# Optimization experiments

Measured on AMD Instinct MI355X. Metric: run time of the kernel, lower is better.

Reference implementation:

```python
"""Hybrid bidirectional encoder trunk (DEPTH layers) applied to two request groups with the same weights.

Inputs:
  x_prompt (BATCH, SEQ, D_MODEL), x_sample (DEC_BATCH, DEC_SEQ, D_MODEL)
  p_prompt (DEPTH, BATCH, SEQ, PLE_DIM), p_sample (DEPTH, DEC_BATCH, DEC_SEQ, PLE_DIM)
  weights stacked over a leading DEPTH axis.
Outputs: (y_prompt (BATCH, SEQ, D_MODEL), y_sample (DEC_BATCH, DEC_SEQ, D_MODEL)).

Each layer: pre-RMSNorm -> one combined input projection whose columns are split into three
parallel head groups (A: dilated sliding-window softmax attention, B: bidirectional GLA,
C: bidirectional multi-scale retention) -> concat -> one output projection -> residual;
pre-RMSNorm squared-ReLU MLP -> residual; gated per-layer input embedding -> residual.
"""
import jax, jax.numpy as jnp
from jax import lax

D_MODEL = 1024
BATCH = 2
SEQ = 16384
DEPTH = 2
DEC_BATCH = 32
DEC_SEQ = 2048

HEAD_DIM = 64
A_HEADS = 8
A_WIDTH = A_HEADS * HEAD_DIM
A_PATTERNS = ((128, 1), (512, 4), (2048, 16))
ROPE_THETA = 500000.0
ROPE_DIM = HEAD_DIM // 4
B_HEADS = 4
B_KDIM = 32
B_VDIM = 64
B_QK = B_HEADS * B_KDIM
B_WIDTH = B_HEADS * B_VDIM
B_GATE_RANK = 16
B_GATE_TAU = 16.0
B_CHUNK = 64
C_HEADS = 4
C_DIM = 64
C_WIDTH = C_HEADS * C_DIM
C_CHUNK = 128
RET_THETA = 10000.0
IN_SPLITS = (A_WIDTH, A_WIDTH, A_WIDTH,
             B_QK, B_QK, B_WIDTH, B_WIDTH, 2 * B_GATE_RANK,
             C_WIDTH, C_WIDTH, C_WIDTH, C_WIDTH)
N_IN = 3 * A_WIDTH + 2 * B_QK + 2 * B_WIDTH + 2 * B_GATE_RANK + 4 * C_WIDTH
MIX_WIDTH = A_WIDTH + B_WIDTH + C_WIDTH
D_FF = 4 * D_MODEL
PLE_DIM = 256
EPS = 1e-6
NEG = -1e30


def rmsnorm(x, g):
    xf = x.astype(jnp.float32)
    y = xf * lax.rsqrt(jnp.mean(xf * xf, axis=-1, keepdims=True) + EPS)
    return (y * g.astype(jnp.float32)).astype(x.dtype)


def head_rmsnorm(x, g):
    b, s, h, d = x.shape
    return rmsnorm(x, g.reshape(h, d)).reshape(b, s, h * d)


def rotary(x, pos, rot_dim, theta):
    half = rot_dim // 2
    inv_freq = 1.0 / (theta ** (jnp.arange(half, dtype=jnp.float32) * (2.0 / rot_dim)))
    ang = pos[:, None] * inv_freq[None, :]
    cos = jnp.cos(ang)[None, :, None, :]
    sin = jnp.sin(ang)[None, :, None, :]
    x1 = x[..., :half]
    x2 = x[..., half:rot_dim]
    return jnp.concatenate([x1 * cos - x2 * sin, x2 * cos + x1 * sin, x[..., rot_dim:]], axis=-1)


def banded_attention(q, k, v, radius):
    n, L, h, d = q.shape
    w = radius
    nb = -(-L // w)
    lp = nb * w
    qb = jnp.pad(q, ((0, 0), (0, lp - L), (0, 0), (0, 0))).reshape(n, nb, w, h, d)

    def windows(t):
        tb = jnp.pad(t, ((0, 0), (w, lp - L + w), (0, 0), (0, 0))).reshape(n, nb + 2, w, h, d)
        return jnp.concatenate([tb[:, :-2], tb[:, 1:-1], tb[:, 2:]], axis=2)

    kw = windows(k)
    vw = windows(v)
    qpos = jnp.arange(nb)[:, None] * w + jnp.arange(w)[None, :]
    kpos = jnp.arange(nb)[:, None] * w - w + jnp.arange(3 * w)[None, :]
    rel = qpos[:, :, None] - kpos[:, None, :]
    mask = (jnp.abs(rel) <= radius) & (kpos[:, None, :] >= 0) & (kpos[:, None, :] < L)
    s = jnp.einsum('nbqhd,nbkhd->nbhqk', qb, kw)
    s = jnp.where(mask[None, :, None], s, NEG)
    m = jnp.max(s, axis=-1, keepdims=True)
    p = jnp.exp(s - m)
    den = jnp.sum(p, axis=-1, keepdims=True)
    o = jnp.einsum('nbhqk,nbkhd->nbqhd', p, vw) / jnp.swapaxes(den, 2, 3)
    lse = jnp.swapaxes((m + jnp.log(den))[..., 0], 2, 3)
    return o.reshape(n, lp, h, d)[:, :L], lse.reshape(n, lp, h)[:, :L]


def dilated_attention(q, k, v):
    b, s, h, d = q.shape
    outs = []
    lses = []
    for window, dil in A_PATTERNS:
        radius = window // (2 * dil)
        n_sub = s // dil

        def to_res(t):
            return t.reshape(b, n_sub, dil, h, d).transpose(0, 2, 1, 3, 4).reshape(b * dil, n_sub, h, d)

        o, lse = banded_attention(to_res(q), to_res(k), to_res(v), radius)
        outs.append(o.reshape(b, dil, n_sub, h, d).transpose(0, 2, 1, 3, 4).reshape(b, s, h, d))
        lses.append(lse.reshape(b, dil, n_sub, h).transpose(0, 2, 1, 3).reshape(b, s, h))
    wts = jax.nn.softmax(jnp.stack(lses), axis=0)
    return jnp.einsum('gbsh,gbshd->bshd', wts, jnp.stack(outs))


def gla_chunked(q, k, v, log_a, strict):
    bn, s, h, kd = q.shape
    vd = v.shape[-1]
    c = B_CHUNK
    nc = s // c

    def chunks(t):
        return t.reshape(bn, nc, c, h, t.shape[-1]).transpose(1, 0, 3, 2, 4)

    qc, kc, vc = chunks(q), chunks(k), chunks(v)
    bc = jnp.cumsum(chunks(log_a), axis=3)
    idx = jnp.arange(c)
    mask = (idx[None, :] < idx[:, None]) if strict else (idx[None, :] <= idx[:, None])

    def step(state, inp):
        qt, kt, vt, bt = inp
        inter = jnp.einsum('bhtk,bhkv->bhtv', qt * jnp.exp(bt), state)
        diff = bt[:, :, :, None, :] - bt[:, :, None, :, :]
        decay = jnp.exp(jnp.where(mask[:, :, None], diff, NEG))
        att = jnp.einsum('bhtk,bhsk,bhtsk->bhts', qt, kt, decay)
        intra = jnp.einsum('bhts,bhsv->bhtv', att, vt)
        blast = bt[:, :, -1:, :]
        new_state = jnp.exp(blast[:, :, 0, :])[..., None] * state + jnp.einsum(
            'bhsk,bhsv->bhkv', kt * jnp.exp(blast - bt), vt)
        return new_state, inter + intra

    _, o = lax.scan(step, jnp.zeros((bn, h, kd, vd), jnp.float32), (qc, kc, vc, bc))
    return o.transpose(1, 0, 3, 2, 4).reshape(bn, s, h, vd)


def retention_chunked(q, k, v, log_gamma, strict):
    bn, s, h, d = q.shape
    c = C_CHUNK
    nc = s // c
    qc = q.reshape(bn, nc, c, h, d)
    kc = k.reshape(bn, nc, c, h, d)
    vc = v.reshape(bn, nc, c, h, d)
    idx = jnp.arange(c, dtype=jnp.float32)
    rel = idx[:, None] - idx[None, :]
    mask = (rel > 0) if strict else (rel >= 0)
    dmat = jnp.where(mask[None], jnp.exp(jnp.where(mask, rel, 0.0)[None] * log_gamma[:, None, None]), 0.0)
    scores = jnp.einsum('bnthd,bnshd->bnhts', qc, kc) * dmat[None, None]
    intra = jnp.einsum('bnhts,bnshe->bnthe', scores, vc)
    kdec = jnp.exp((c - 1.0 - idx)[None, :] * log_gamma[:, None])
    chunk_kv = jnp.einsum('bnshd,bnshe,hs->nbhde', kc, vc, kdec)
    chunk_decay = jnp.exp(c * log_gamma)[None, :, None, None]

    def step(r, kv):
        return chunk_decay * r + kv, r

    _, r_prev = lax.scan(step, jnp.zeros((bn, h, d, d), jnp.float32), chunk_kv)
    qdec = jnp.exp((idx + 1.0)[None, :] * log_gamma[:, None])
    inter = jnp.einsum('bnthd,nbhde,ht->bnthe', qc, r_prev, qdec)
    return (intra + inter).reshape(bn, s, h, d)


def rev(t):
    return t[:, ::-1]


def trunk_layer(h, ple, ln_mix, w_in, attn_q_norm, attn_k_norm, gla_gate_up, gla_gate_bias,
                gla_out_norm, ret_decay_raw, ret_out_norm, w_out, ln_mlp, w_mlp_in, w_mlp_out,
                ln_pe, w_pe_gate, w_pe_proj):
    bn, s, _ = h.shape
    dt = h.dtype
    f32 = jnp.float32
    u = rmsnorm(h, ln_mix)
    z = (u @ w_in).astype(f32)
    points = []
    acc = 0
    for width in IN_SPLITS[:-1]:
        acc += width
        points.append(acc)
    aq, ak, av, bq, bk, bv, br, bg, cq, ck, cv, cg = jnp.split(z, points, axis=-1)
    pos = jnp.arange(s, dtype=f32)

    aq = rotary(rmsnorm(aq.reshape(bn, s, A_HEADS, HEAD_DIM), attn_q_norm), pos, ROPE_DIM, ROPE_THETA) * (HEAD_DIM ** -0.5)
    ak = rotary(rmsnorm(ak.reshape(bn, s, A_HEADS, HEAD_DIM), attn_k_norm), pos, ROPE_DIM, ROPE_THETA)
    av = av.reshape(bn, s, A_HEADS, HEAD_DIM)
    o_a = dilated_attention(aq, ak, av).reshape(bn, s, A_WIDTH)

    bq = bq.reshape(bn, s, B_HEADS, B_KDIM) * (B_KDIM ** -0.5)
    bk = bk.reshape(bn, s, B_HEADS, B_KDIM)
    bv = bv.reshape(bn, s, B_HEADS, B_VDIM)
    glr = bg.reshape(bn, s, 2, B_GATE_RANK)
    gate_logits = jnp.einsum('bsjr,jrk->jbsk', glr, gla_gate_up.astype(f32)) + gla_gate_bias.astype(f32)[:, None, None, :]
    log_a = (jax.nn.log_sigmoid(gate_logits) / B_GATE_TAU).reshape(2, bn, s, B_HEADS, B_KDIM)
    o_bf = gla_chunked(bq, bk, bv, log_a[0], False)
    o_bb = rev(gla_chunked(rev(bq), rev(bk), rev(bv), rev(log_a[1]), True))
    o_b = head_rmsnorm(o_bf + o_bb, gla_out_norm) * jax.nn.silu(br)

    cq = rotary(cq.reshape(bn, s, C_HEADS, C_DIM), pos, C_DIM, RET_THETA)
    ck = rotary(ck.reshape(bn, s, C_HEADS, C_DIM), pos, C_DIM, RET_THETA) * (C_DIM ** -0.5)
    cv = cv.reshape(bn, s, C_HEADS, C_DIM)
    log_gamma = jax.nn.log_sigmoid(ret_decay_raw.astype(f32))
    o_cf = retention_chunked(cq, ck, cv, log_gamma[0], False)
    o_cb = rev(retention_chunked(rev(cq), rev(ck), rev(cv), log_gamma[1], True))
    o_c = head_rmsnorm(o_cf + o_cb, ret_out_norm) * jax.nn.silu(cg)

    mix = jnp.concatenate([o_a, o_b, o_c], axis=-1).astype(dt)
    h = h + mix @ w_out

    m = rmsnorm(h, ln_mlp)
    h = h + jnp.square(jax.nn.relu(m @ w_mlp_in)) @ w_mlp_out

    gate = jax.nn.sigmoid(rmsnorm(h, ln_pe) @ w_pe_gate)
    return h + gate * (ple @ w_pe_proj)


def run_trunk(x, p, ln_mix, w_in, attn_q_norm, attn_k_norm, gla_gate_up, gla_gate_bias,
              gla_out_norm, ret_decay_raw, ret_out_norm, w_out, ln_mlp, w_mlp_in, w_mlp_out,
              ln_pe, w_pe_gate, w_pe_proj):
    h = x
    for i in range(DEPTH):
        h = trunk_layer(h, p[i], ln_mix[i], w_in[i], attn_q_norm[i], attn_k_norm[i],
                        gla_gate_up[i], gla_gate_bias[i], gla_out_norm[i], ret_decay_raw[i],
                        ret_out_norm[i], w_out[i], ln_mlp[i], w_mlp_in[i], w_mlp_out[i],
                        ln_pe[i], w_pe_gate[i], w_pe_proj[i])
    return h


def setup_inputs(seed: int = 0) -> dict:
    key = jax.random.key(seed)
    ks = jax.random.split(key, 24)
    f32 = jnp.float32

    def nrm(k, shape, scale):
        return jax.random.normal(k, shape, f32) * scale

    ret_base = jnp.log(2.0 ** (5.0 + jnp.arange(C_HEADS, dtype=f32)) - 1.0)
    return {
        'x_prompt': nrm(ks[0], (BATCH, SEQ, D_MODEL), 1.0),
        'x_sample': nrm(ks[1], (DEC_BATCH, DEC_SEQ, D_MODEL), 1.0),
        'p_prompt': nrm(ks[2], (DEPTH, BATCH, SEQ, PLE_DIM), 1.0),
        'p_sample': nrm(ks[3], (DEPTH, DEC_BATCH, DEC_SEQ, PLE_DIM), 1.0),
        'ln_mix': 1.0 + nrm(ks[4], (DEPTH, D_MODEL), 0.02),
        'w_in': nrm(ks[5], (DEPTH, D_MODEL, N_IN), D_MODEL ** -0.5),
        'attn_q_norm': 1.0 + nrm(ks[6], (DEPTH, HEAD_DIM), 0.02),
        'attn_k_norm': 1.0 + nrm(ks[7], (DEPTH, HEAD_DIM), 0.02),
        'gla_gate_up': nrm(ks[8], (DEPTH, 2, B_GATE_RANK, B_QK), B_GATE_RANK ** -0.5),
        'gla_gate_bias': nrm(ks[9], (DEPTH, 2, B_QK), 0.1),
        'gla_out_norm': 1.0 + nrm(ks[10], (DEPTH, B_WIDTH), 0.02),
        'ret_decay_raw': ret_base[None, None, :] + nrm(ks[11], (DEPTH, 2, C_HEADS), 0.1),
        'ret_out_norm': 1.0 + nrm(ks[12], (DEPTH, C_WIDTH), 0.02),
        'w_out': nrm(ks[13], (DEPTH, MIX_WIDTH, D_MODEL), MIX_WIDTH ** -0.5),
        'ln_mlp': 1.0 + nrm(ks[14], (DEPTH, D_MODEL), 0.02),
        'w_mlp_in': nrm(ks[15], (DEPTH, D_MODEL, D_FF), D_MODEL ** -0.5),
        'w_mlp_out': nrm(ks[16], (DEPTH, D_FF, D_MODEL), D_FF ** -0.5),
        'ln_pe': 1.0 + nrm(ks[17], (DEPTH, D_MODEL), 0.02),
        'w_pe_gate': nrm(ks[18], (DEPTH, D_MODEL, D_MODEL), D_MODEL ** -0.5),
        'w_pe_proj': nrm(ks[19], (DEPTH, PLE_DIM, D_MODEL), PLE_DIM ** -0.5),
    }


def reference(x_prompt, x_sample, p_prompt, p_sample, ln_mix, w_in, attn_q_norm, attn_k_norm,
              gla_gate_up, gla_gate_bias, gla_out_norm, ret_decay_raw, ret_out_norm, w_out,
              ln_mlp, w_mlp_in, w_mlp_out, ln_pe, w_pe_gate, w_pe_proj):
    y_prompt = run_trunk(x_prompt, p_prompt, ln_mix, w_in, attn_q_norm, attn_k_norm,
                         gla_gate_up, gla_gate_bias, gla_out_norm, ret_decay_raw, ret_out_norm,
                         w_out, ln_mlp, w_mlp_in, w_mlp_out, ln_pe, w_pe_gate, w_pe_proj)
    y_sample = run_trunk(x_sample, p_sample, ln_mix, w_in, attn_q_norm, attn_k_norm,
                         gla_gate_up, gla_gate_bias, gla_out_norm, ret_decay_raw, ret_out_norm,
                         w_out, ln_mlp, w_mlp_in, w_mlp_out, ln_pe, w_pe_gate, w_pe_proj)
    return (y_prompt, y_sample)
```

## Files before the change

### kernel.hip

```cpp
#include <hip/hip_runtime.h>
#include <hip/hip_cooperative_groups.h>
#include <cstdio>
#include <cstdint>
namespace cg = cooperative_groups;

typedef unsigned short bf16_t;
typedef short bf16x8 __attribute__((ext_vector_type(8)));
typedef float f32x4 __attribute__((ext_vector_type(4)));
typedef unsigned u32x4 __attribute__((ext_vector_type(4)));
typedef unsigned u32x2 __attribute__((ext_vector_type(2)));

constexpr int D = 1024, MG = 32768, NGROUPS = 3, NLAYER = 2;
constexpr int ZW = 3584, DFF = 4096, PLE = 256, NIN = 3360;
constexpr int NTHR = 512;
constexpr int NCH = MG / 64;
constexpr int NCR = MG / 128;
constexpr float EPS = 1e-6f;
constexpr int ZC_AQ = 0, ZC_AK = 512, ZC_AV = 1024, ZC_BQ = 1536, ZC_BK = 1664, ZC_BV = 1792, ZC_BR = 2048,
              ZC_GF = 2304, ZC_GB = 2432, ZC_CQ = 2560, ZC_CK = 2816, ZC_CV = 3072, ZC_CG = 3328;
constexpr size_t WO_IN = 0, WO_OUT = WO_IN + (size_t)ZW * D, WO_MI = WO_OUT + (size_t)D * D, WO_MO = WO_MI + (size_t)DFF * D,
                 WO_PG = WO_MO + (size_t)D * DFF, WO_PP = WO_PG + (size_t)D * D, W_LAYER = WO_PP + (size_t)D * PLE;
constexpr size_t WS_WT = 0;
constexpr size_t WS_TAB = WS_WT + W_LAYER * 2 * NLAYER;
constexpr size_t WS_HB = WS_TAB + (size_t)16384 * 40 * 2 * 4;
constexpr size_t WS_HB1 = WS_HB + (size_t)MG * D * 2;
constexpr size_t WS_SSQ = WS_HB1 + (size_t)MG * D * 2;
constexpr size_t WS_Z = WS_SSQ + (size_t)3 * MG * 16 * 4;
constexpr size_t WS_MIX = WS_Z + (size_t)MG * ZW * 2;
constexpr size_t WS_HID = WS_MIX + (size_t)MG * D * 2;
constexpr size_t WS_PB = WS_HID + (size_t)MG * DFF * 2;
constexpr size_t WS_PLE = WS_PB + (size_t)MG * D * 2;
constexpr size_t WS_GS = WS_PLE + (size_t)NLAYER * MG * PLE * 2;
constexpr size_t WS_GD = WS_GS + (size_t)2 * NCH * 4 * 2048 * 4;
constexpr size_t WS_RS = WS_GD + (size_t)2 * NCH * 4 * 32 * 4;
constexpr size_t WS_BAR = WS_RS + (size_t)2 * NCR * 4 * 4096 * 4;
constexpr size_t WS_END = WS_BAR + 16384;

constexpr int LDS_BYTES = 139264;

extern __shared__ __attribute__((aligned(16))) unsigned char g_lds[];

struct Params {
    const float* x_prompt; const float* x_sample; const float* p_prompt; const float* p_sample;
    const float* ln_mix; const float* w_in; const float* attn_q_norm; const float* attn_k_norm;
    const float* gla_gate_up; const float* gla_gate_bias; const float* gla_out_norm; const float* ret_decay_raw;
    const float* ret_out_norm; const float* w_out; const float* ln_mlp; const float* w_mlp_in; const float* w_mlp_out;
    const float* ln_pe; const float* w_pe_gate; const float* w_pe_proj;
    float* out; unsigned char* ws;
};

typedef float f32x2_t __attribute__((ext_vector_type(2)));
typedef __bf16 bf16x2_t __attribute__((ext_vector_type(2)));
__device__ __forceinline__ unsigned cvt_pk_bf16(float lo, float hi) { const f32x2_t v = {lo, hi}; return __builtin_bit_cast(unsigned, __builtin_convertvector(v, bf16x2_t)); }
__device__ __forceinline__ float bf2f(unsigned short b) { return __uint_as_float(((unsigned)b) << 16); }
__device__ __forceinline__ float bflo(unsigned w) { return __uint_as_float(w << 16); }
__device__ __forceinline__ float bfhi(unsigned w) { return __uint_as_float(w & 0xffff0000u); }
__device__ __forceinline__ bf16x8 pack8(const float (&v)[8]) {
    u32x4 w; w.x = cvt_pk_bf16(v[0], v[1]); w.y = cvt_pk_bf16(v[2], v[3]); w.z = cvt_pk_bf16(v[4], v[5]); w.w = cvt_pk_bf16(v[6], v[7]);
    return __builtin_bit_cast(bf16x8, w);
}
__device__ __forceinline__ void unpack8(bf16x8 b, float (&v)[8]) {
    u32x4 w = __builtin_bit_cast(u32x4, b);
    v[0] = bflo(w.x); v[1] = bfhi(w.x); v[2] = bflo(w.y); v[3] = bfhi(w.y); v[4] = bflo(w.z); v[5] = bfhi(w.z); v[6] = bflo(w.w); v[7] = bfhi(w.w);
}
typedef short v4i16_t __attribute__((ext_vector_type(4)));
__device__ __forceinline__ bf16x8 gather8(const bf16_t* tile  , int stride, int qi) {
    const bf16_t* p = tile + (qi >> 2) * stride + 4 * (qi & 3);
    const v4i16_t lo = __builtin_amdgcn_ds_read_tr16_b64_v4i16((__attribute__((address_space(3))) v4i16_t*)p);
    const v4i16_t hi = __builtin_amdgcn_ds_read_tr16_b64_v4i16((__attribute__((address_space(3))) v4i16_t*)(p + 4 * stride));
    bf16x8 r; r[0] = lo[0]; r[1] = lo[1]; r[2] = lo[2]; r[3] = lo[3]; r[4] = hi[0]; r[5] = hi[1]; r[6] = hi[2]; r[7] = hi[3];
    return r;
}
__device__ __forceinline__ bf16x8 ld8f_pack(const float* p) {
    f32x4 a = *(const f32x4*)p, b = *(const f32x4*)(p + 4);
    u32x4 w; w.x = cvt_pk_bf16(a.x, a.y); w.y = cvt_pk_bf16(a.z, a.w); w.z = cvt_pk_bf16(b.x, b.y); w.w = cvt_pk_bf16(b.z, b.w);
    return __builtin_bit_cast(bf16x8, w);
}
__device__ __forceinline__ int opaque_tid() { int t = threadIdx.x; asm volatile("" : "+v"(t)); return t; }
#define LDS_FENCE() asm volatile("s_waitcnt lgkmcnt(0)" ::: "memory")
#define MFMA16(a, b, c) __builtin_amdgcn_mfma_f32_16x16x32_bf16((a), (b), (c), 0, 0, 0)

constexpr int BM = 256, BK = 64, HALF = 128, HT = HALF * BK;
__device__ __forceinline__ int lds_byte(int r, int c) {
    int st = (r >> 4) * 2 + (c >> 5), rr = r & 15, cc = c & 31, ob = rr * 64 + cc * 2;
    return st * 1024 + (ob ^ (((ob >> 9) & 1) << 5));
}
__device__ __forceinline__ void stage_rc(int b, int& R, int& C) {
    int st = b / 1024, sb = b % 1024, swz = sb ^ (((sb >> 9) & 1) << 5);
    R = (st >> 1) * 16 + swz / 64; C = (st & 1) * 32 + (swz % 64) / 2;
}
__device__ __forceinline__ bool tile_of(int L, int nM, int nN, int& pm, int& pn) {
    const int nwg = nM * nN; if (L >= nwg) return false;
    int wgid = L; { const int q = nwg / 8, r = nwg % 8, xcd = wgid % 8, off = wgid / 8; wgid = (xcd < r ? xcd * (q + 1) : r * (q + 1) + (xcd - r) * q) + off; }
    const int nig = 8 * nN, gid = wgid / nig, fm = gid * 8, gsz = (nM - fm) < 8 ? (nM - fm) : 8;
    pm = fm + ((wgid % nig) % gsz); pn = (wgid % nig) / gsz; return true;
}

template <class Epi>
__device__ __forceinline__ void gemm_tile(const bf16_t* __restrict__ A, int lda, const bf16_t* __restrict__ Bt, int ldb, int K, int brow, int bcol, const Epi& epi) {
    const int tid = opaque_tid();
    bf16_t* shm = (bf16_t*)g_lds;
#define SA(b, h) (shm + ((b) * 2 + (h)) * HT)
#define SB(b, h) (shm + (4 + (b) * 2 + (h)) * HT)
#define STAGE(P, BASE, LD, br, kt) do { const int _so = ((br) * (LD) + (kt) * BK) * 2; \
    for (int _i = 0; _i < 2; ++_i) { \
      __builtin_amdgcn_raw_ptr_buffer_load_lds(((&(LD) == &lda) ? rsA : rsB), (__attribute__((address_space(3))) void*)((char*)(P) + wid * 1024 + _i * 8192), 16, \
          ((&(LD) == &lda) ? offA[_i] : offB[_i]), _so, 0, 0); } } while (0)
#define LDA(dst, b, h) for (int m = 0; m < 4; ++m) for (int k = 0; k < 2; ++k) \
    dst[m][k] = *reinterpret_cast<const bf16x8*>((char*)SA(b, h) + lds_byte(wr * 64 + m * 16 + fr, k * 32 + fq * 8))
#define LDB(dst, b, h) for (int n = 0; n < 2; ++n) for (int k = 0; k < 2; ++k) \
    dst[n][k] = *reinterpret_cast<const bf16x8*>((char*)SB(b, h) + lds_byte(wc * 32 + n * 16 + fr, k * 32 + fq * 8))
#define MMA(ai, bj, At, Bt_) do { __builtin_amdgcn_s_setprio(1); \
    for (int m = 0; m < 4; ++m) for (int n = 0; n < 2; ++n) for (int k = 0; k < 2; ++k) \
      acc[ai][bj][m][n] = __builtin_amdgcn_mfma_f32_16x16x32_bf16(At[m][k], Bt_[n][k], acc[ai][bj][m][n], 0, 0, 0); \
    __builtin_amdgcn_s_setprio(0); } while (0)
#define WAIT_V(n) asm volatile("s_waitcnt vmcnt(" #n ")" ::: "memory")
#define WAIT_L(n) asm volatile("s_waitcnt lgkmcnt(" #n ")" ::: "memory")
#define BAR __builtin_amdgcn_s_barrier()
#define SCHED __builtin_amdgcn_sched_barrier(0)
    const int wid = __builtin_amdgcn_readfirstlane(tid >> 6), lane = tid & 63, wr = wid >> 2, wc = wid & 3, fr = lane & 15, fq = lane >> 4;
    f32x4 acc[2][2][4][2] = {};
    bf16x8 At[4][2], B0[2][2], B1[2][2];
    const int nt = K / BK;
    const __amdgpu_buffer_rsrc_t rsA = __builtin_amdgcn_make_buffer_rsrc((void*)A, (short)0, 0x7ffffff0, 0x00020000);
    const __amdgpu_buffer_rsrc_t rsB = __builtin_amdgcn_make_buffer_rsrc((void*)Bt, (short)0, 0x7ffffff0, 0x00020000);
    unsigned offA[2], offB[2];
    for (int _i = 0; _i < 2; ++_i) { int _r, _c; stage_rc(tid * 16 + _i * 8192, _r, _c); offA[_i] = (unsigned)(_r * lda + _c) * 2u; offB[_i] = (unsigned)(_r * ldb + _c) * 2u; }
    STAGE(SB(0, 0), Bt, ldb, bcol, 0); STAGE(SA(0, 0), A, lda, brow, 0);
    STAGE(SB(0, 1), Bt, ldb, bcol + HALF, 0); STAGE(SA(0, 1), A, lda, brow + HALF, 0);
    if (wr == 1) BAR;
    WAIT_V(4); BAR;
    STAGE(SB(1, 0), Bt, ldb, bcol, 1); STAGE(SA(1, 0), A, lda, brow, 1); STAGE(SB(1, 1), Bt, ldb, bcol + HALF, 1);
    WAIT_V(6); BAR;
#pragma unroll 1
    for (int t = 0; t < nt - 2; t += 2) {
        LDB(B0, 0, 0); SCHED; LDA(At, 0, 0); STAGE(SA(1, 1), A, lda, brow + HALF, t + 1);
        WAIT_L(8); BAR; WAIT_L(0); MMA(0, 0, At, B0); BAR; SCHED;
        LDB(B1, 0, 1); STAGE(SB(0, 0), Bt, ldb, bcol, t + 2);
        BAR; WAIT_L(0); MMA(0, 1, At, B1); BAR;
        LDA(At, 0, 1); STAGE(SA(0, 0), A, lda, brow, t + 2);
        BAR; WAIT_L(0); MMA(1, 0, At, B0); BAR; SCHED;
        STAGE(SB(0, 1), Bt, ldb, bcol + HALF, t + 2);
        WAIT_V(6); BAR; MMA(1, 1, At, B1); BAR;
        LDB(B0, 1, 0); SCHED; LDA(At, 1, 0); STAGE(SA(0, 1), A, lda, brow + HALF, t + 2);
        WAIT_L(8); BAR; WAIT_L(0); MMA(0, 0, At, B0); BAR; SCHED;
        LDB(B1, 1, 1); STAGE(SB(1, 0), Bt, ldb, bcol, t + 3);
        BAR; WAIT_L(0); MMA(0, 1, At, B1); BAR;
        LDA(At, 1, 1); STAGE(SA(1, 0), A, lda, brow, t + 3);
        BAR; WAIT_L(0); MMA(1, 0, At, B0); BAR; SCHED;
        STAGE(SB(1, 1), Bt, ldb, bcol + HALF, t + 3);
        WAIT_V(6); BAR; MMA(1, 1, At, B1); BAR;
    }
    { LDB(B0, 0, 0); LDA(At, 0, 0); STAGE(SA(1, 1), A, lda, brow + HALF, nt - 1);
      BAR; WAIT_L(0); MMA(0, 0, At, B0); BAR;
      LDB(B1, 0, 1); BAR; WAIT_L(0); MMA(0, 1, At, B1); BAR;
      LDA(At, 0, 1); WAIT_V(4); BAR; WAIT_L(0); MMA(1, 0, At, B0); MMA(1, 1, At, B1); BAR; }
    { LDB(B0, 1, 0); LDA(At, 1, 0); WAIT_V(2); BAR; WAIT_L(0); MMA(0, 0, At, B0); BAR;
      LDB(B1, 1, 1); WAIT_V(0); BAR; WAIT_L(0); MMA(0, 1, At, B1); BAR;
      LDA(At, 1, 1); BAR; WAIT_L(0); MMA(1, 0, At, B0); MMA(1, 1, At, B1); BAR; }
    if (wr == 0) BAR;
    float* ep = (float*)g_lds;
    __syncthreads();
#pragma unroll
    for (int ai = 0; ai < 2; ++ai) {
        if (ai) __syncthreads();
#pragma unroll
        for (int bj = 0; bj < 2; ++bj)
#pragma unroll
            for (int m = 0; m < 4; ++m)
#pragma unroll
                for (int n = 0; n < 2; ++n)
#pragma unroll
                    for (int j = 0; j < 4; ++j)
                        ep[(wr * 64 + m * 16 + fq * 4 + j) * 260 + bj * HALF + wc * 32 + n * 16 + fr] = acc[ai][bj][m][n][j];
        __syncthreads();
        int lane_e = tid & 63; asm volatile("" : "+v"(lane_e));
        const int row0 = brow + ai * HALF + wid * 16;
        const float rsv = epi.begin(row0, lane_e);
#pragma unroll 4
        for (int i = 0; i < 16; ++i) {
            const f32x4 v = *(const f32x4*)(ep + (wid * 16 + i) * 260 + 4 * lane_e);
            epi.row(v, row0 + i, bcol + 4 * lane_e, lane_e, __shfl(rsv, 4 * i));
        }
    }
    __syncthreads();
#undef SA
#undef SB
#undef STAGE
#undef LDA
#undef LDB
#undef MMA
}

template <class Epi>
__device__ __forceinline__ void gemm_phase(const bf16_t* A, int lda, const bf16_t* Bt, int ldb, int M, int N, int K, const Epi& epi) {
    const int nM = M / BM, nN = N / BM;
    for (int i = 0;; ++i) {
        int pm, pn; if (!tile_of(i * (int)gridDim.x + (int)blockIdx.x, nM, nN, pm, pn)) break;
        gemm_tile(A, lda, Bt, ldb, K, pm * BM, pn * BM, epi);
    }
}

__device__ __forceinline__ float rstd16(const float* ssq, int row0, int lane) {
    const f32x4 q = *(const f32x4*)(ssq + (size_t)(row0 + (lane >> 2)) * 16 + 4 * (lane & 3));
    float s = (q.x + q.y) + (q.z + q.w); s += __shfl_xor(s, 1); s += __shfl_xor(s, 2);
    return rsqrtf(s * (1.0f / D) + EPS);
}
__device__ __forceinline__ float seg_sum16(float s) { s += __shfl_xor(s, 1); s += __shfl_xor(s, 2); s += __shfl_xor(s, 4); s += __shfl_xor(s, 8); return s; }
__device__ __forceinline__ void st4_bf16(bf16_t* d, float a, float b, float c, float e) { u32x2 w; w.x = cvt_pk_bf16(a, b); w.y = cvt_pk_bf16(c, e); *(u32x2*)d = w; }

struct EpiIn {
    bf16_t* Z; const float* ssq; const float* qn; const float* kn; const float* gbias; const float* tab; int smask;
    __device__ __forceinline__ float begin(int row0, int lane) const { return rstd16(ssq, row0, lane); }
    __device__ __forceinline__ void row(f32x4 v, int row, int col, int lane, float rstd) const {
        const int pos = row & smask, c = col & 63, sl = lane & 15;
        bf16_t* dst = Z + (size_t)row * ZW + col;
        if (col < ZC_AV) {
            const bool isq = col < ZC_AK;
            const f32x4 gn = *(const f32x4*)((isq ? qn : kn) + c);
            const float ss = seg_sum16((v.x * v.x + v.y * v.y) + (v.z * v.z + v.w * v.w));
            const float r = rsqrtf(ss * rstd * rstd * (1.0f / 64) + EPS) * rstd * (isq ? 0.125f : 1.0f);
            v.x *= r * gn.x; v.y *= r * gn.y; v.z *= r * gn.z; v.w *= r * gn.w;
            f32x4 pv; pv.x = __shfl_xor(v.x, 2); pv.y = __shfl_xor(v.y, 2); pv.z = __shfl_xor(v.z, 2); pv.w = __shfl_xor(v.w, 2);
            if (sl < 4) {
                const float* cs = tab + (size_t)pos * 80 + 2 * (c & 7);
                const f32x4 t0 = *(const f32x4*)cs, t1 = *(const f32x4*)(cs + 4);
                if (sl < 2) { v.x = v.x * t0.x - pv.x * t0.y; v.y = v.y * t0.z - pv.y * t0.w; v.z = v.z * t1.x - pv.z * t1.y; v.w = v.w * t1.z - pv.w * t1.w; }
                else        { v.x = v.x * t0.x + pv.x * t0.y; v.y = v.y * t0.z + pv.y * t0.w; v.z = v.z * t1.x + pv.z * t1.y; v.w = v.w * t1.z + pv.w * t1.w; }
            }
            st4_bf16(dst, v.x, v.y, v.z, v.w);
        } else if (col >= ZC_GF && col < ZC_CQ) {
            const f32x4 bb = *(const f32x4*)(gbias + (col - ZC_GF));
            float x[4] = {v.x * rstd + bb.x, v.y * rstd + bb.y, v.z * rstd + bb.z, v.w * rstd + bb.w}; unsigned short hb[4];
#pragma unroll
            for (int i = 0; i < 4; ++i) { const float ls = fminf(x[i], 0.f) - __logf(1.0f + __expf(-fabsf(x[i]))); const _Float16 hv = (_Float16)(ls * 0.0625f); hb[i] = __builtin_bit_cast(unsigned short, hv); }
            u32x2 w; w.x = hb[0] | ((unsigned)hb[1] << 16); w.y = hb[2] | ((unsigned)hb[3] << 16);
            *(u32x2*)dst = w;
        } else if (col >= ZC_CQ && col < ZC_CV) {
            const float sc = rstd * ((col >= ZC_CK) ? 0.125f : 1.0f);
            v.x *= sc; v.y *= sc; v.z *= sc; v.w *= sc;
            f32x4 pv; pv.x = __shfl_xor(v.x, 8); pv.y = __shfl_xor(v.y, 8); pv.z = __shfl_xor(v.z, 8); pv.w = __shfl_xor(v.w, 8);
            const float* cs = tab + (size_t)pos * 80 + 16 + 2 * (c & 31);
            const f32x4 t0 = *(const f32x4*)cs, t1 = *(const f32x4*)(cs + 4);
            if (sl < 8) { v.x = v.x * t0.x - pv.x * t0.y; v.y = v.y * t0.z - pv.y * t0.w; v.z = v.z * t1.x - pv.z * t1.y; v.w = v.w * t1.z - pv.w * t1.w; }
            else        { v.x = v.x * t0.x + pv.x * t0.y; v.y = v.y * t0.z + pv.y * t0.w; v.z = v.z * t1.x + pv.z * t1.y; v.w = v.w * t1.z + pv.w * t1.w; }
            st4_bf16(dst, v.x, v.y, v.z, v.w);
        } else {
            const float sc = rstd * ((col >= ZC_BQ && col < ZC_BK) ? 0.17677669529663687f : 1.0f);
            st4_bf16(dst, v.x * sc, v.y * sc, v.z * sc, v.w * sc);
        }
    }
};

struct EpiRes {
    const bf16_t* HBin; bf16_t* HBout; float* ssq;
    __device__ __forceinline__ float begin(int, int) const { return 0.f; }
    __device__ __forceinline__ void row(f32x4 v, int row, int col, int lane, float) const {
        const u32x2 hw = *(const u32x2*)(HBin + (size_t)row * D + col);
        f32x4 h = {bflo(hw.x) + v.x, bfhi(hw.x) + v.y, bflo(hw.y) + v.z, bfhi(hw.y) + v.w};
        u32x2 w; w.x = cvt_pk_bf16(h.x, h.y); w.y = cvt_pk_bf16(h.z, h.w);
        *(u32x2*)(HBout + (size_t)row * D + col) = w;
        h.x = bflo(w.x); h.y = bfhi(w.x); h.z = bflo(w.y); h.w = bfhi(w.y);
        const float ss = seg_sum16((h.x * h.x + h.y * h.y) + (h.z * h.z + h.w * h.w));
        if ((lane & 15) == 0) ssq[(size_t)row * 16 + (col >> 6)] = ss;
    }
};

struct EpiMlpIn {
    bf16_t* HID; const float* ssq;
    __device__ __forceinline__ float begin(int row0, int lane) const { return rstd16(ssq, row0, lane); }
    __device__ __forceinline__ void row(f32x4 v, int row, int col, int, float rstd) const {
        const float a = fmaxf(v.x * rstd, 0.f), b = fmaxf(v.y * rstd, 0.f), c = fmaxf(v.z * rstd, 0.f), e = fmaxf(v.w * rstd, 0.f);
        st4_bf16(HID + (size_t)row * DFF + col, a * a, b * b, c * c, e * e);
    }
};

struct EpiPlain {
    bf16_t* O; int ldo;
    __device__ __forceinline__ float begin(int, int) const { return 0.f; }
    __device__ __forceinline__ void row(f32x4 v, int row, int col, int, float) const { st4_bf16(O + (size_t)row * ldo + col, v.x, v.y, v.z, v.w); }
};

struct EpiPeGate {
    float* Hout; const bf16_t* HBin; bf16_t* HBout; float* ssq_out; const float* ssq_in; const bf16_t* PB; int write_f32;
    __device__ __forceinline__ float begin(int row0, int lane) const { return rstd16(ssq_in, row0, lane); }
    __device__ __forceinline__ void row(f32x4 v, int row, int col, int lane, float rstd) const {
        const u32x2 pw = *(const u32x2*)(PB + (size_t)row * D + col);
        const u32x2 hw = *(const u32x2*)(HBin + (size_t)row * D + col);
        f32x4 h;
        h.x = bflo(hw.x) + bflo(pw.x) / (1.0f + __expf(-v.x * rstd)); h.y = bfhi(hw.x) + bfhi(pw.x) / (1.0f + __expf(-v.y * rstd));
        h.z = bflo(hw.y) + bflo(pw.y) / (1.0f + __expf(-v.z * rstd)); h.w = bfhi(hw.y) + bfhi(pw.y) / (1.0f + __expf(-v.w * rstd));
        if (write_f32) *(f32x4*)(Hout + (size_t)row * D + col) = h;
        u32x2 w; w.x = cvt_pk_bf16(h.x, h.y); w.y = cvt_pk_bf16(h.z, h.w);
        *(u32x2*)(HBout + (size_t)row * D + col) = w;
        h.x = bflo(w.x); h.y = bfhi(w.x); h.z = bflo(w.y); h.w = bfhi(w.y);
        const float ss = seg_sum16((h.x * h.x + h.y * h.y) + (h.z * h.z + h.w * h.w));
        if ((lane & 15) == 0) ssq_out[(size_t)row * 16 + (col >> 6)] = ss;
    }
};

template <class F>
__device__ __forceinline__ void transpose_item(bf16_t* Wt, int K, int k0, int n0, const F& src) {
    const int tid = opaque_tid();
    float* tile = (float*)g_lds;
#pragma unroll
    for (int i = 0; i < 8; ++i) { const int kk = (tid >> 6) + 8 * i, nn = tid & 63; tile[kk * 65 + nn] = src(k0 + kk, n0 + nn); }
    __syncthreads();
    { const int nn = tid >> 3, kc = tid & 7; float t[8];
#pragma unroll
      for (int j = 0; j < 8; ++j) t[j] = tile[(8 * kc + j) * 65 + nn];
      *(bf16x8*)(Wt + (size_t)(n0 + nn) * K + k0 + 8 * kc) = pack8(t); }
    __syncthreads();
}

__device__ __forceinline__ void phase_weights(const Params& p) {
    bf16_t* WT = (bf16_t*)(p.ws + WS_WT);
    constexpr int I_IN = 16 * (ZW / 64), I_OUT = 16 * 16, I_MI = 16 * 64, I_MO = 64 * 16, I_PG = 16 * 16, I_PP = 4 * 16;
    constexpr int I_L = I_IN + I_OUT + I_MI + I_MO + I_PG + I_PP;
    for (int it = blockIdx.x; it < NLAYER * I_L; it += gridDim.x) {
        const int l = it / I_L; int r = it % I_L;
        bf16_t* W = WT + (size_t)l * W_LAYER;
        if (r < I_IN) {
            const int kb = r / (ZW / 64), nb = r % (ZW / 64);
            const float* w = p.w_in + (size_t)l * D * NIN; const float* g = p.ln_mix + l * D; const float* gu = p.gla_gate_up + (size_t)l * 2 * 16 * 128;
            transpose_item(W + WO_IN, D, kb * 64, nb * 64, [&](int k, int c) -> float {
                float v;
                if (c < ZC_GF) v = w[(size_t)k * NIN + c];
                else if (c < ZC_CQ) { const int j = (c - ZC_GF) >> 7, kk = (c - ZC_GF) & 127; float s = 0.f;
                    for (int rr = 0; rr < 16; ++rr) s += w[(size_t)k * NIN + 2304 + 16 * j + rr] * gu[(j * 16 + rr) * 128 + kk];
                    v = s; }
                else v = w[(size_t)k * NIN + (c - 224)];
                return v * g[k]; });
            continue; }
        r -= I_IN;
        if (r < I_OUT) { const float* w = p.w_out + (size_t)l * D * D;
            transpose_item(W + WO_OUT, D, (r / 16) * 64, (r % 16) * 64, [&](int k, int c) -> float { return w[(size_t)k * D + c]; }); continue; }
        r -= I_OUT;
        if (r < I_MI) { const float* w = p.w_mlp_in + (size_t)l * D * DFF; const float* g = p.ln_mlp + l * D;
            transpose_item(W + WO_MI, D, (r / 64) * 64, (r % 64) * 64, [&](int k, int c) -> float { return w[(size_t)k * DFF + c] * g[k]; }); continue; }
        r -= I_MI;
        if (r < I_MO) { const float* w = p.w_mlp_out + (size_t)l * DFF * D;
            transpose_item(W + WO_MO, DFF, (r / 16) * 64, (r % 16) * 64, [&](int k, int c) -> float { return w[(size_t)k * D + c]; }); continue; }
        r -= I_MO;
        if (r < I_PG) { const float* w = p.w_pe_gate + (size_t)l * D * D; const float* g = p.ln_pe + l * D;
            transpose_item(W + WO_PG, D, (r / 16) * 64, (r % 16) * 64, [&](int k, int c) -> float { return w[(size_t)k * D + c] * g[k]; }); continue; }
        r -= I_PG;
        { const float* w = p.w_pe_proj + (size_t)l * PLE * D;
            transpose_item(W + WO_PP, PLE, (r / 16) * 64, (r % 16) * 64, [&](int k, int c) -> float { return w[(size_t)k * D + c]; }); }
    }
    float* tab = (float*)(p.ws + WS_TAB);
    for (int e = blockIdx.x * NTHR + threadIdx.x; e < 16384 * 40; e += gridDim.x * NTHR) {
        const int pos = e / 40, i = e % 40;
        const double invf = (i < 8) ? exp(-(double)i * (log(500000.0) / 8.0)) : exp(-(double)(i - 8) * (log(10000.0) / 32.0));
        double ang = (double)pos * invf; ang -= 6.283185307179586476925 * floor(ang * 0.15915494309189533577);
        tab[2 * e] = (float)cos(ang); tab[2 * e + 1] = (float)sin(ang);
    }
}

__device__ __forceinline__ void phase_init(const Params& p, int g) {
    const int tid = opaque_tid();
    const float* x = (g == 0) ? p.x_prompt : p.x_sample + (size_t)(g - 1) * MG * D;
    bf16_t* HB = (bf16_t*)(p.ws + WS_HB); float* ssq = (float*)(p.ws + WS_SSQ);
    const int lane = tid & 63, gw = blockIdx.x * 8 + (tid >> 6), NGW = gridDim.x * 8;
    for (int row = gw; row < MG; row += NGW) {
#pragma unroll
        for (int j = 0; j < 4; ++j) {
            f32x4 v = *(const f32x4*)(x + (size_t)row * D + 256 * j + 4 * lane);
            u32x2 w; w.x = cvt_pk_bf16(v.x, v.y); w.y = cvt_pk_bf16(v.z, v.w);
            *(u32x2*)(HB + (size_t)row * D + 256 * j + 4 * lane) = w;
            v.x = bflo(w.x); v.y = bfhi(w.x); v.z = bflo(w.y); v.w = bfhi(w.y);
            float s = (v.x * v.x + v.y * v.y) + (v.z * v.z + v.w * v.w);
            s += __shfl_xor(s, 1); s += __shfl_xor(s, 2); s += __shfl_xor(s, 4); s += __shfl_xor(s, 8);
            if ((lane & 15) == 0) ssq[(size_t)row * 16 + (lane >> 4) + 4 * j] = s;
        }
    }
    bf16_t* PL = (bf16_t*)(p.ws + WS_PLE);
    for (int l = 0; l < NLAYER; ++l) {
        const float* src = (g == 0) ? p.p_prompt + (size_t)l * MG * PLE : p.p_sample + ((size_t)l * 2 * MG + (size_t)(g - 1) * MG) * PLE;
        bf16_t* dst = PL + (size_t)l * MG * PLE;
        for (size_t e = (size_t)(blockIdx.x * NTHR + tid) * 8; e < (size_t)MG * PLE; e += (size_t)gridDim.x * NTHR * 8)
            *(bf16x8*)(dst + e) = ld8f_pack(src + e);
    }
}

struct AttnLd { bf16x8 ka0, ka1, kb0, kb1; u32x4 v0, v1, v2, v3; };
__device__ __forceinline__ void attn_geom(int f, int r, int n0, int& dsh, int& cb) {
    const int p = f < 12 ? 0 : (f < 18 ? 1 : 2); const int i2 = f - (p == 0 ? 0 : (p == 1 ? 12 : 18));
    dsh = 2 * p; cb = (r >> dsh) + (16 >> dsh) * n0 - 64 + 32 * i2;
}
__device__ __forceinline__ AttnLd attn_load(const bf16_t* __restrict__ zq, int S, int head, int r, int n0, int lane, int f) {
    int dsh, cb; attn_geom(f, r, n0, dsh, cb);
    const int qi = lane & 15, g = lane >> 4, rd = r & ((1 << dsh) - 1), ncls = S >> dsh;
    const int cA = cb + 8 * (qi >> 2) + (qi & 3), cB = cA + 4;
    const int cAc = min(max(cA, 0), ncls - 1), cBc = min(max(cB, 0), ncls - 1);
    const bf16_t* kA = zq + (size_t)(rd + (cAc << dsh)) * ZW + ZC_AK + head * 64 + 8 * g;
    const bf16_t* kB = zq + (size_t)(rd + (cBc << dsh)) * ZW + ZC_AK + head * 64 + 8 * g;
    AttnLd L;
    L.ka0 = *(const bf16x8*)kA; L.ka1 = *(const bf16x8*)(kA + 32); L.kb0 = *(const bf16x8*)kB; L.kb1 = *(const bf16x8*)(kB + 32);
    const int cv0 = cb + (lane >> 3);
    const bf16_t* vb = zq + ZC_AV + head * 64 + 8 * (lane & 7);
    L.v0 = *(const u32x4*)(vb + (size_t)(rd + (min(max(cv0, 0), ncls - 1) << dsh)) * ZW);
    L.v1 = *(const u32x4*)(vb + (size_t)(rd + (min(max(cv0 + 8, 0), ncls - 1) << dsh)) * ZW);
    L.v2 = *(const u32x4*)(vb + (size_t)(rd + (min(max(cv0 + 16, 0), ncls - 1) << dsh)) * ZW);
    L.v3 = *(const u32x4*)(vb + (size_t)(rd + (min(max(cv0 + 24, 0), ncls - 1) << dsh)) * ZW);
    return L;
}
__device__ __forceinline__ bf16x8 attn_softmax_step(const f32x4& sA, const f32x4& sB, int cb, int cq, int ncls, int g, float& m, float& lsum, f32x4 (&O)[4]) {
    float s[8]; bool ok[8];
#pragma unroll
    for (int j = 0; j < 8; ++j) { const int c = cb + 8 * g + j; const int dd = c - cq;
        ok[j] = (c >= 0) && (c < ncls) && (dd <= 64) && (dd >= -64);
        s[j] = ok[j] ? (j < 4 ? sA[j] : sB[j - 4]) : -1e30f; }
    float mx = fmaxf(fmaxf(fmaxf(s[0], s[1]), fmaxf(s[2], s[3])), fmaxf(fmaxf(s[4], s[5]), fmaxf(s[6], s[7])));
    mx = fmaxf(mx, __shfl_xor(mx, 16)); mx = fmaxf(mx, __shfl_xor(mx, 32));
    const float mn = fmaxf(m, mx), alpha = __expf(m - mn);
    m = mn;
    float pj[8], ps_ = 0.f;
#pragma unroll
    for (int j = 0; j < 8; ++j) { pj[j] = ok[j] ? __expf(s[j] - mn) : 0.f; ps_ += pj[j]; }
    lsum = lsum * alpha + ps_;
#pragma unroll
    for (int nbk = 0; nbk < 4; ++nbk) O[nbk] *= alpha;
    return pack8(pj);
}
__device__ __forceinline__ void attn_lds_step(const bf16_t* Kt, const bf16_t* Vt, int rowb, const bf16x8& q0, const bf16x8& q1, int cb, int cq, int ncls,
                                              int qi, int g, float& m, float& lsum, f32x4 (&O)[4]) {
    const bf16_t* kA = Kt + (rowb + 8 * (qi >> 2) + (qi & 3)) * 72 + 8 * g;
    const bf16x8 ka0 = *(const bf16x8*)kA, ka1 = *(const bf16x8*)(kA + 32), kb0 = *(const bf16x8*)(kA + 4 * 72), kb1 = *(const bf16x8*)(kA + 4 * 72 + 32);
    f32x4 sA = {0.f, 0.f, 0.f, 0.f}, sB = {0.f, 0.f, 0.f, 0.f};
    sA = MFMA16(ka0, q0, sA); sA = MFMA16(ka1, q1, sA);
    sB = MFMA16(kb0, q0, sB); sB = MFMA16(kb1, q1, sB);
    const bf16x8 P = attn_softmax_step(sA, sB, cb, cq, ncls, g, m, lsum, O);
#pragma unroll
    for (int nbk = 0; nbk < 4; ++nbk) O[nbk] = MFMA16(gather8(Vt + (rowb + 8 * g) * 68 + 16 * nbk, 68, qi), P, O[nbk]);
}
__device__ __forceinline__ void attn_stage(const bf16_t* __restrict__ zq, int head, bf16_t* Kt, bf16_t* Vt, int nrows, int c0, int ncls, int rd, int dsh, int tid) {
    for (int idx = tid; idx < nrows * 16; idx += NTHR) {
        const int i = idx >> 4, ch = idx & 15, isv = ch >> 3, c8 = ch & 7;
        const int c = min(max(c0 + i, 0), ncls - 1);
        const u32x4 v = *(const u32x4*)(zq + (size_t)(rd + (c << dsh)) * ZW + (isv ? ZC_AV : ZC_AK) + head * 64 + 8 * c8);
        if (isv) { bf16_t* d = Vt + i * 68 + 8 * c8; *(u32x2*)d = (u32x2){v.x, v.y}; *(u32x2*)(d + 4) = (u32x2){v.z, v.w}; }
        else *(u32x4*)(Kt + i * 72 + 8 * c8) = v;
    }
}
__device__ __forceinline__ void attn_item(const bf16_t* __restrict__ Z, bf16_t* __restrict__ MIX, int S, int it) {
    const int tid = opaque_tid();
    __syncthreads();
    const int wave = tid >> 6, lane = tid & 63, qi = lane & 15, g = lane >> 4;
    const int nblk = S >> 8;
    const int pb = it % nblk; const int t1 = it / nblk; const int head = t1 & 7, seq = t1 >> 3;
    const int P0 = pb * 256, n0 = pb * 16;
    const bf16_t* zq = Z + (size_t)seq * S * ZW;
    bf16_t* Kt = (bf16_t*)g_lds;
    bf16_t* Vt = (bf16_t*)(g_lds + 57600);
    bf16_t* Vs = (bf16_t*)g_lds + wave * (32 * 68);
    int rt[2]; rt[0] = 4 * (wave >> 1) + (wave & 1); rt[1] = rt[0] + 2;
    bf16x8 q0[2], q1[2]; float m[2] = {-1e30f, -1e30f}, lsum[2] = {0.f, 0.f}; f32x4 O[2][4] = {};
#pragma unroll
    for (int ti = 0; ti < 2; ++ti) { const bf16_t* qp = zq + (size_t)(P0 + rt[ti] + 16 * qi) * ZW + ZC_AQ + head * 64 + 8 * g; q0[ti] = *(const bf16x8*)qp; q1[ti] = *(const bf16x8*)(qp + 32); }
    {
        bf16_t* Vs1 = Vs + 8 * (32 * 68);
        AttnLd cur0 = attn_load(zq, S, head, rt[0], n0, lane, 18), cur1 = attn_load(zq, S, head, rt[1], n0, lane, 18);
#pragma unroll 1
        for (int f = 18; f < 23; ++f) {
            const AttnLd nxt0 = attn_load(zq, S, head, rt[0], n0, lane, f < 22 ? f + 1 : 22), nxt1 = attn_load(zq, S, head, rt[1], n0, lane, f < 22 ? f + 1 : 22);
            const int cb = n0 - 64 + 32 * (f - 18), ncls = S >> 4, cq = n0 + qi;
            f32x4 sA0 = {0.f, 0.f, 0.f, 0.f}, sB0 = {0.f, 0.f, 0.f, 0.f}, sA1 = {0.f, 0.f, 0.f, 0.f}, sB1 = {0.f, 0.f, 0.f, 0.f};
            sA0 = MFMA16(cur0.ka0, q0[0], sA0); sA1 = MFMA16(cur1.ka0, q0[1], sA1); sB0 = MFMA16(cur0.kb0, q0[0], sB0); sB1 = MFMA16(cur1.kb0, q0[1], sB1);
            sA0 = MFMA16(cur0.ka1, q1[0], sA0); sA1 = MFMA16(cur1.ka1, q1[1], sA1); sB0 = MFMA16(cur0.kb1, q1[0], sB0); sB1 = MFMA16(cur1.kb1, q1[1], sB1);
            LDS_FENCE();
            { bf16_t* d = Vs + (lane >> 3) * 68 + 8 * (lane & 7);
              *(u32x2*)d = (u32x2){cur0.v0.x, cur0.v0.y}; *(u32x2*)(d + 4) = (u32x2){cur0.v0.z, cur0.v0.w};
              *(u32x2*)(d + 8 * 68) = (u32x2){cur0.v1.x, cur0.v1.y}; *(u32x2*)(d + 8 * 68 + 4) = (u32x2){cur0.v1.z, cur0.v1.w};
              *(u32x2*)(d + 16 * 68) = (u32x2){cur0.v2.x, cur0.v2.y}; *(u32x2*)(d + 16 * 68 + 4) = (u32x2){cur0.v2.z, cur0.v2.w};
              *(u32x2*)(d + 24 * 68) = (u32x2){cur0.v3.x, cur0.v3.y}; *(u32x2*)(d + 24 * 68 + 4) = (u32x2){cur0.v3.z, cur0.v3.w};
              d = Vs1 + (lane >> 3) * 68 + 8 * (lane & 7);
              *(u32x2*)d = (u32x2){cur1.v0.x, cur1.v0.y}; *(u32x2*)(d + 4) = (u32x2){cur1.v0.z, cur1.v0.w};
              *(u32x2*)(d + 8 * 68) = (u32x2){cur1.v1.x, cur1.v1.y}; *(u32x2*)(d + 8 * 68 + 4) = (u32x2){cur1.v1.z, cur1.v1.w};
              *(u32x2*)(d + 16 * 68) = (u32x2){cur1.v2.x, cur1.v2.y}; *(u32x2*)(d + 16 * 68 + 4) = (u32x2){cur1.v2.z, cur1.v2.w};
              *(u32x2*)(d + 24 * 68) = (u32x2){cur1.v3.x, cur1.v3.y}; *(u32x2*)(d + 24 * 68 + 4) = (u32x2){cur1.v3.z, cur1.v3.w}; }
            const bf16x8 P0_ = attn_softmax_step(sA0, sB0, cb, cq, ncls, g, m[0], lsum[0], O[0]);
            const bf16x8 P1_ = attn_softmax_step(sA1, sB1, cb, cq, ncls, g, m[1], lsum[1], O[1]);
            LDS_FENCE();
#pragma unroll
            for (int nbk = 0; nbk < 4; ++nbk) { O[0][nbk] = MFMA16(gather8(Vs + (8 * g) * 68 + 16 * nbk, 68, qi), P0_, O[0][nbk]); O[1][nbk] = MFMA16(gather8(Vs1 + (8 * g) * 68 + 16 * nbk, 68, qi), P1_, O[1][nbk]); }
            cur0 = nxt0; cur1 = nxt1;
        }
        LDS_FENCE();
    }
    __syncthreads();
    attn_stage(zq, head, Kt, Vt, 400, P0 - 64, S, 0, 0, tid);
    __syncthreads();
#pragma unroll 1
    for (int i2 = 0; i2 < 12; ++i2) {
        attn_lds_step(Kt, Vt, rt[0] + 32 * i2, q0[0], q1[0], P0 + rt[0] - 64 + 32 * i2, P0 + rt[0] + 16 * qi, S, qi, g, m[0], lsum[0], O[0]);
        attn_lds_step(Kt, Vt, rt[1] + 32 * i2, q0[1], q1[1], P0 + rt[1] - 64 + 32 * i2, P0 + rt[1] + 16 * qi, S, qi, g, m[1], lsum[1], O[1]);
    }
#pragma unroll
    for (int rho = 0; rho < 2; ++rho) {
        __syncthreads();
        attn_stage(zq, head, Kt, Vt, 200, (P0 >> 2) - 64, S >> 2, 2 * rho, 2, tid);
        attn_stage(zq, head, Kt + 200 * 72, Vt + 200 * 68, 200, (P0 >> 2) - 64, S >> 2, 2 * rho + 1, 2, tid);
        __syncthreads();
        const int r = rt[rho], cls = (r & 3) - 2 * rho, c0 = (P0 >> 2) + (r >> 2);
#pragma unroll 2
        for (int i2 = 0; i2 < 6; ++i2)
            attn_lds_step(Kt + cls * 200 * 72, Vt + cls * 200 * 68, (r >> 2) + 32 * i2, q0[rho], q1[rho], c0 - 64 + 32 * i2, c0 + 4 * qi, S >> 2, qi, g, m[rho], lsum[rho], O[rho]);
    }
#pragma unroll
    for (int ti = 0; ti < 2; ++ti) {
        float l = lsum[ti]; l += __shfl_xor(l, 16); l += __shfl_xor(l, 32);
        const float inv = 1.0f / l;
        bf16_t* op = MIX + ((size_t)seq * S + P0 + rt[ti] + 16 * qi) * D + head * 64 + 4 * g;
#pragma unroll
        for (int nbk = 0; nbk < 4; ++nbk) st4_bf16(op + 16 * nbk, O[ti][nbk].x * inv, O[ti][nbk].y * inv, O[ti][nbk].z * inv, O[ti][nbk].w * inv);
    }
    __syncthreads();
}

__device__ __forceinline__ float h2f(unsigned short b) { return (float)__builtin_bit_cast(_Float16, b); }

__device__ __forceinline__ void stage_v4(const bf16_t* __restrict__ Z, size_t tok0, int zc, bf16_t* Vt, int nrows) {
    const int tid = opaque_tid();
    for (int idx = tid; idx < nrows * 32; idx += NTHR) {
        const int t = idx >> 5, ch = idx & 31, hh = ch >> 3, c8 = ch & 7;
        const u32x4 v = *(const u32x4*)(Z + (tok0 + t) * ZW + zc + ch * 8);
        bf16_t* d = Vt + ((size_t)hh * nrows + t) * 68 + c8 * 8;
        *(u32x2*)d = (u32x2){v.x, v.y}; *(u32x2*)(d + 4) = (u32x2){v.z, v.w};
    }
}

__device__ __forceinline__ void gla_cum(const bf16_t* __restrict__ Z, size_t tok0, int h, int dir, int lane, float (&cum)[32], float& tot) {
    const int kk = lane & 31, hf = lane >> 5;
    const bf16_t* src = Z + (tok0 + 32 * hf) * ZW + ZC_GF + dir * 128 + h * 32 + kk;
    float part = 0.f;
#pragma unroll
    for (int i = 0; i < 32; ++i) { cum[i] = h2f(src[(size_t)i * ZW]); part += cum[i]; }
    const float other = __shfl_xor(part, 32);
    tot = part + other;
    if (dir == 0) { float run = hf ? other : 0.f;
#pragma unroll
        for (int i = 0; i < 32; ++i) { run += cum[i]; cum[i] = run; } }
    else { float run = hf ? 0.f : other;
#pragma unroll
        for (int i = 31; i >= 0; --i) { run += cum[i]; cum[i] = run; } }
}

__device__ __forceinline__ void gla1_item(const bf16_t* __restrict__ Z, float* __restrict__ GS, float* __restrict__ GD, int ci) {
    const int tid = opaque_tid();
    __syncthreads();
    const int wave = tid >> 6, lane = tid & 63, qi = lane & 15, g = lane >> 4;
    const int h = wave >> 1, dir = wave & 1;
    const size_t tok0 = (size_t)ci * 64;
    bf16_t* Vt = (bf16_t*)g_lds;
    bf16_t* Ks = (bf16_t*)g_lds + 4 * 64 * 68 + wave * (64 * 36);
    stage_v4(Z, tok0, ZC_BV, Vt, 64);
    float cum[32], tot;
    gla_cum(Z, tok0, h, dir, lane, cum, tot);
    { const int kk = lane & 31, hf = lane >> 5;
      const bf16_t* ksrc = Z + (tok0 + 32 * hf) * ZW + ZC_BK + h * 32 + kk;
#pragma unroll
      for (int i = 0; i < 32; ++i) { const float kv = bf2f(ksrc[(size_t)i * ZW]) * __expf(tot - cum[i]);
          Ks[(32 * hf + i) * 36 + kk] = (bf16_t)(cvt_pk_bf16(kv, 0.f) & 0xffffu); }
      if (hf == 0) GD[(((size_t)dir * NCH + ci) * 4 + h) * 32 + kk] = __expf(tot); }
    __syncthreads();
    f32x4 acc[4][2] = {};
#pragma unroll
    for (int ks = 0; ks < 2; ++ks) {
        bf16x8 bfr[2];
#pragma unroll
        for (int kb = 0; kb < 2; ++kb) bfr[kb] = gather8(Ks + (32 * ks + 8 * g) * 36 + 16 * kb , 36, qi);
#pragma unroll
        for (int eb = 0; eb < 4; ++eb) { const bf16x8 af = gather8(Vt + ((size_t)h * 64 + 32 * ks + 8 * g) * 68 + 16 * eb , 68, qi);
#pragma unroll
            for (int kb = 0; kb < 2; ++kb) acc[eb][kb] = MFMA16(af, bfr[kb], acc[eb][kb]); }
    }
    float* dst = GS + (((size_t)dir * NCH + ci) * 4 + h) * 2048;
#pragma unroll
    for (int eb = 0; eb < 4; ++eb)
#pragma unroll
        for (int kb = 0; kb < 2; ++kb)
#pragma unroll
            for (int i = 0; i < 4; ++i) dst[(16 * eb + 4 * g + i) * 32 + 16 * kb + qi] = acc[eb][kb][i];
    __syncthreads();
}

__device__ __forceinline__ void gla3_item(const bf16_t* __restrict__ Z, const float* __restrict__ GS, bf16_t* __restrict__ MIX, const float* __restrict__ gnorm, int ci) {
    const int tid = opaque_tid();
    __syncthreads();
    const int wave = tid >> 6, lane = tid & 63, qi = lane & 15, g = lane >> 4;
    const size_t tok0 = (size_t)ci * 64;
    bf16_t* Vt = (bf16_t*)g_lds;
    float* CUM = (float*)(g_lds + 4 * 64 * 68 * 2);
    stage_v4(Z, tok0, ZC_BV, Vt, 64);
    { const int h = wave >> 1, dir = wave & 1; float cum[32], tot;
      gla_cum(Z, tok0, h, dir, lane, cum, tot);
      const int kk = lane & 31, hf = lane >> 5; float* cd = CUM + ((size_t)(h * 2 + dir) * 64 + 32 * hf) * 32 + kk;
#pragma unroll
      for (int i = 0; i < 32; ++i) cd[i * 32] = cum[i]; }
    __syncthreads();
    const int h = wave >> 1;
    const float* cF = CUM + (size_t)(h * 2 + 0) * 64 * 32; const float* cB = CUM + (size_t)(h * 2 + 1) * 64 * 32;
    const float* sF = GS + (((size_t)0 * NCH + ci) * 4 + h) * 2048; const float* sB = GS + (((size_t)1 * NCH + ci) * 4 + h) * 2048;
    bf16x8 SFf[4], SBf[4];
#pragma unroll
    for (int eb = 0; eb < 4; ++eb) { SFf[eb] = ld8f_pack(sF + (16 * eb + qi) * 32 + 8 * g); SBf[eb] = ld8f_pack(sB + (16 * eb + qi) * 32 + 8 * g); }
    bf16x8 KFf[2][2], KBf[2][2];
#pragma unroll
    for (int sg = 0; sg < 2; ++sg)
#pragma unroll
        for (int blk = 0; blk < 2; ++blk) {
            const int s = 32 * sg + 8 * (qi >> 2) + (qi & 3) + 4 * blk;
            float kv[8], a[8], b[8]; unpack8(*(const bf16x8*)(Z + (tok0 + s) * ZW + ZC_BK + h * 32 + 8 * g), kv);
#pragma unroll
            for (int j = 0; j < 8; ++j) { a[j] = kv[j] * __expf(-cF[s * 32 + 8 * g + j]); b[j] = kv[j] * __expf(-cB[s * 32 + 8 * g + j]); }
            KFf[sg][blk] = pack8(a); KBf[sg][blk] = pack8(b);
        }
#pragma unroll 1
    for (int tbi = 0; tbi < 2; ++tbi) {
        const int t = 16 * (2 * (wave & 1) + tbi) + qi;
        bf16x8 Qf, Qb;
        { float qv[8], a[8], b[8]; unpack8(*(const bf16x8*)(Z + (tok0 + t) * ZW + ZC_BQ + h * 32 + 8 * g), qv);
#pragma unroll
          for (int j = 0; j < 8; ++j) { a[j] = qv[j] * __expf(cF[t * 32 + 8 * g + j]); b[j] = qv[j] * __expf(cB[t * 32 + 8 * g + j]); }
          Qf = pack8(a); Qb = pack8(b); }
        f32x4 acc[4] = {};
#pragma unroll
        for (int eb = 0; eb < 4; ++eb) { acc[eb] = MFMA16(SFf[eb], Qf, acc[eb]); acc[eb] = MFMA16(SBf[eb], Qb, acc[eb]); }
#pragma unroll
        for (int sg = 0; sg < 2; ++sg) {
            f32x4 aF[2], aB[2];
#pragma unroll
            for (int blk = 0; blk < 2; ++blk) {
                const f32x4 z4 = {0.f, 0.f, 0.f, 0.f};
                aF[blk] = MFMA16(KFf[sg][blk], Qf, z4); aB[blk] = MFMA16(KBf[sg][blk], Qb, z4);
            }
            float pj[8];
#pragma unroll
            for (int j = 0; j < 8; ++j) { const int s = 32 * sg + 8 * g + j; pj[j] = (s <= t) ? (j < 4 ? aF[0][j] : aF[1][j - 4]) : (j < 4 ? aB[0][j] : aB[1][j - 4]); }
            const bf16x8 P = pack8(pj);
#pragma unroll
            for (int eb = 0; eb < 4; ++eb) acc[eb] = MFMA16(gather8(Vt + ((size_t)h * 64 + 32 * sg + 8 * g) * 68 + 16 * eb , 68, qi), P, acc[eb]);
        }
        float ss = 0.f;
#pragma unroll
        for (int eb = 0; eb < 4; ++eb) ss += (acc[eb].x * acc[eb].x + acc[eb].y * acc[eb].y) + (acc[eb].z * acc[eb].z + acc[eb].w * acc[eb].w);
        ss += __shfl_xor(ss, 16); ss += __shfl_xor(ss, 32);
        const float rn = rsqrtf(ss * (1.0f / 64) + EPS);
#pragma unroll
        for (int eb = 0; eb < 4; ++eb) { const int e = 16 * eb + 4 * g;
            const u32x2 brw = *(const u32x2*)(Z + (tok0 + t) * ZW + ZC_BR + h * 64 + e);
            const f32x4 gn = *(const f32x4*)(gnorm + h * 64 + e);
            const float b0 = bflo(brw.x), b1 = bfhi(brw.x), b2 = bflo(brw.y), b3 = bfhi(brw.y);
            const float o0 = acc[eb].x * rn * gn.x * (b0 / (1.f + __expf(-b0))), o1 = acc[eb].y * rn * gn.y * (b1 / (1.f + __expf(-b1)));
            const float o2 = acc[eb].z * rn * gn.z * (b2 / (1.f + __expf(-b2))), o3 = acc[eb].w * rn * gn.w * (b3 / (1.f + __expf(-b3)));
            u32x2 w; w.x = cvt_pk_bf16(o0, o1); w.y = cvt_pk_bf16(o2, o3);
            *(u32x2*)(MIX + (tok0 + t) * D + 512 + h * 64 + e) = w; }
    }
    __syncthreads();
}

__device__ __forceinline__ void ret1_item(const bf16_t* __restrict__ Z, float* __restrict__ RS, const float* __restrict__ lgam, int item) {
    const int tid = opaque_tid();
    __syncthreads();
    const int wave = tid >> 6, lane = tid & 63, qi = lane & 15, g = lane >> 4;
    const int ci = item >> 1, hp = item & 1;
    const size_t tok0 = (size_t)ci * 128;
    bf16_t* Vt = (bf16_t*)g_lds;
    bf16_t* Kt = Vt + 2 * 128 * 68;
    for (int idx = tid; idx < 128 * 16 * 2; idx += NTHR) {
        const int which = idx >> 11, r = idx & 2047, t = r >> 4, ch = r & 15, hh = ch >> 3, c8 = ch & 7;
        const u32x4 v = *(const u32x4*)(Z + (tok0 + t) * ZW + (which ? ZC_CK : ZC_CV) + hp * 128 + ch * 8);
        bf16_t* d = (which ? Kt : Vt) + ((size_t)hh * 128 + t) * 68 + c8 * 8;
        *(u32x2*)d = (u32x2){v.x, v.y}; *(u32x2*)(d + 4) = (u32x2){v.z, v.w};
    }
    __syncthreads();
    const int hh = wave >> 2, dir = (wave >> 1) & 1, eh = wave & 1, head = 2 * hp + hh;
    const float lg = lgam[dir * 4 + head];
    f32x4 acc[2][4] = {};
#pragma unroll 1
    for (int ks = 0; ks < 4; ++ks) {
        float w[8];
#pragma unroll
        for (int j = 0; j < 8; ++j) { const int s = 32 * ks + 8 * g + j; w[j] = __expf(lg * (float)(dir ? s : 127 - s)); }
        bf16x8 bfr[4];
#pragma unroll
        for (int db = 0; db < 4; ++db) { float kv[8]; unpack8(gather8(Kt + ((size_t)hh * 128 + 32 * ks + 8 * g) * 68 + 16 * db , 68, qi), kv);
#pragma unroll
            for (int j = 0; j < 8; ++j) kv[j] *= w[j];
            bfr[db] = pack8(kv); }
#pragma unroll
        for (int ebi = 0; ebi < 2; ++ebi) { const bf16x8 af = gather8(Vt + ((size_t)hh * 128 + 32 * ks + 8 * g) * 68 + 16 * (2 * eh + ebi) , 68, qi);
#pragma unroll
            for (int db = 0; db < 4; ++db) acc[ebi][db] = MFMA16(af, bfr[db], acc[ebi][db]); }
    }
    float* dst = RS + (((size_t)dir * NCR + ci) * 4 + head) * 4096;
#pragma unroll
    for (int ebi = 0; ebi < 2; ++ebi)
#pragma unroll
        for (int db = 0; db < 4; ++db)
#pragma unroll
            for (int i = 0; i < 4; ++i) dst[(16 * (2 * eh + ebi) + 4 * g + i) * 64 + 16 * db + qi] = acc[ebi][db][i];
    __syncthreads();
}

__device__ __forceinline__ void ret3_item(const bf16_t* __restrict__ Z, const float* __restrict__ RS, bf16_t* __restrict__ MIX, const float* __restrict__ rnorm, const float* __restrict__ lgam, int ci) {
    const int tid = opaque_tid();
    __syncthreads();
    const int wave = tid >> 6, lane = tid & 63, qi = lane & 15, g = lane >> 4;
    const size_t tok0 = (size_t)ci * 128;
    bf16_t* Vt = (bf16_t*)g_lds;
    stage_v4(Z, tok0, ZC_CV, Vt, 128);
    __syncthreads();
    const int h = wave >> 1;
    const float lg0 = lgam[h], lg1 = lgam[4 + h];
    const float* rF = RS + (((size_t)0 * NCR + ci) * 4 + h) * 4096; const float* rB = RS + (((size_t)1 * NCR + ci) * 4 + h) * 4096;
    bf16x8 RF[4][2], RB[4][2];
#pragma unroll
    for (int eb = 0; eb < 4; ++eb) { const float* pf = rF + (16 * eb + qi) * 64 + 8 * g; const float* pb = rB + (16 * eb + qi) * 64 + 8 * g;
        RF[eb][0] = ld8f_pack(pf); RF[eb][1] = ld8f_pack(pf + 32); RB[eb][0] = ld8f_pack(pb); RB[eb][1] = ld8f_pack(pb + 32); }
#pragma unroll 1
    for (int tbi = 0; tbi < 4; ++tbi) {
        const int t = 16 * (4 * (wave & 1) + tbi) + qi;
        const bf16_t* qp = Z + (tok0 + t) * ZW + ZC_CQ + h * 64 + 8 * g;
        const bf16x8 q0 = *(const bf16x8*)qp, q1 = *(const bf16x8*)(qp + 32);
        f32x4 aI[4] = {}, aF[4] = {}, aB[4] = {};
#pragma unroll
        for (int eb = 0; eb < 4; ++eb) {
            aF[eb] = MFMA16(RF[eb][0], q0, aF[eb]); aF[eb] = MFMA16(RF[eb][1], q1, aF[eb]);
            aB[eb] = MFMA16(RB[eb][0], q0, aB[eb]); aB[eb] = MFMA16(RB[eb][1], q1, aB[eb]);
        }
#pragma unroll 1
        for (int sg = 0; sg < 4; ++sg) {
            f32x4 sc[2];
#pragma unroll
            for (int blk = 0; blk < 2; ++blk) {
                const int s = 32 * sg + 8 * (qi >> 2) + (qi & 3) + 4 * blk;
                const bf16_t* kp = Z + (tok0 + s) * ZW + ZC_CK + h * 64 + 8 * g;
                f32x4 z4 = {0.f, 0.f, 0.f, 0.f};
                z4 = MFMA16(*(const bf16x8*)kp, q0, z4); z4 = MFMA16(*(const bf16x8*)(kp + 32), q1, z4); sc[blk] = z4;
            }
            float pj[8];
#pragma unroll
            for (int j = 0; j < 8; ++j) { const int s = 32 * sg + 8 * g + j; const int dd = t - s;
                const float dec = (dd >= 0) ? __expf(lg0 * (float)dd) : __expf(lg1 * (float)(-dd));
                pj[j] = (j < 4 ? sc[0][j] : sc[1][j - 4]) * dec; }
            const bf16x8 P = pack8(pj);
#pragma unroll
            for (int eb = 0; eb < 4; ++eb) aI[eb] = MFMA16(gather8(Vt + ((size_t)h * 128 + 32 * sg + 8 * g) * 68 + 16 * eb , 68, qi), P, aI[eb]);
        }
        const float wf = __expf(lg0 * (float)(t + 1)), wb = __expf(lg1 * (float)(128 - t));
        float ss = 0.f;
#pragma unroll
        for (int eb = 0; eb < 4; ++eb) { aI[eb] = aI[eb] + aF[eb] * wf + aB[eb] * wb;
            ss += (aI[eb].x * aI[eb].x + aI[eb].y * aI[eb].y) + (aI[eb].z * aI[eb].z + aI[eb].w * aI[eb].w); }
        ss += __shfl_xor(ss, 16); ss += __shfl_xor(ss, 32);
        const float rn = rsqrtf(ss * (1.0f / 64) + EPS);
#pragma unroll
        for (int eb = 0; eb < 4; ++eb) { const int e = 16 * eb + 4 * g;
            const u32x2 gw = *(const u32x2*)(Z + (tok0 + t) * ZW + ZC_CG + h * 64 + e);
            const f32x4 gn = *(const f32x4*)(rnorm + h * 64 + e);
            const float b0 = bflo(gw.x), b1 = bfhi(gw.x), b2 = bflo(gw.y), b3 = bfhi(gw.y);
            const float o0 = aI[eb].x * rn * gn.x * (b0 / (1.f + __expf(-b0))), o1 = aI[eb].y * rn * gn.y * (b1 / (1.f + __expf(-b1)));
            const float o2 = aI[eb].z * rn * gn.z * (b2 / (1.f + __expf(-b2))), o3 = aI[eb].w * rn * gn.w * (b3 / (1.f + __expf(-b3)));
            u32x2 w; w.x = cvt_pk_bf16(o0, o1); w.y = cvt_pk_bf16(o2, o3);
            *(u32x2*)(MIX + (tok0 + t) * D + 768 + h * 64 + e) = w; }
    }
    __syncthreads();
}

__device__ __forceinline__ void phase_scan(float* __restrict__ GS, const float* __restrict__ GD, float* __restrict__ RS, const float* __restrict__ lgam, int S) {
    const int tid = opaque_tid();
    const int lgn = (S == 16384) ? 1 : 4, nseq = 1 << lgn, ncg = S / 64, ncr = S / 128;
    const int gtid = blockIdx.x * NTHR + tid, gth = gridDim.x * NTHR;
    const int n_gla = 2 * nseq * 4 * 2048, n_ret = 2 * nseq * 4 * 4096;
    for (int idx = gtid; idx < n_gla + n_ret; idx += gth) {
        if (idx < n_gla) {
            const int el = idx & 2047, hh = (idx >> 11) & 3, sq = (idx >> 13) & (nseq - 1), dir = (idx >> 13) >> lgn, kk = el & 31;
            float st = 0.f;
#pragma unroll 16
            for (int i = 0; i < ncg; ++i) { const int c = dir ? ncg - 1 - i : i; const size_t cgi = (size_t)sq * ncg + c;
                float* a = GS + (((size_t)dir * NCH + cgi) * 4 + hh) * 2048 + el; const float dec = GD[(((size_t)dir * NCH + cgi) * 4 + hh) * 32 + kk];
                const float tmp = *a; *a = st; st = dec * st + tmp; }
        } else {
            const int j = idx - n_gla; const int el = j & 4095, hh = (j >> 12) & 3, sq = (j >> 14) & (nseq - 1), dir = (j >> 14) >> lgn;
            const float dec = __expf(128.f * lgam[dir * 4 + hh]);
            float st = 0.f;
#pragma unroll 16
            for (int i = 0; i < ncr; ++i) { const int c = dir ? ncr - 1 - i : i; const size_t cgi = (size_t)sq * ncr + c;
                float* a = RS + (((size_t)dir * NCR + cgi) * 4 + hh) * 4096 + el;
                const float tmp = *a; *a = st; st = dec * st + tmp; }
        }
    }
}

#define XB_TMO      128
#define XB_XCNT(j)  (256  + 64 * (j))
#define XB_XSUB(j)  (1280 + 64 * (j))
#define XB_XGEN(j)  (2304 + 64 * (j))
#define XB_TOP      3328
#define XB_TOPGEN   3392
#define XCD_BAR_WORDS 3456
#define XB_SPIN_CAP (1u << 22)
#define LAS __attribute__((address_space(3)))
__device__ __forceinline__ unsigned xb_ld(unsigned* p)              { return __hip_atomic_load(p, __ATOMIC_RELAXED, __HIP_MEMORY_SCOPE_AGENT); }
__device__ __forceinline__ unsigned xb_add(unsigned* p, unsigned v) { return __hip_atomic_fetch_add(p, v, __ATOMIC_RELAXED, __HIP_MEMORY_SCOPE_AGENT); }
__device__ __forceinline__ unsigned xb_xcc_id() { return (unsigned)__builtin_amdgcn_s_getreg((3 << 11) | 20) & 0xFu; }
#define XB_SPIN(cond, bar) do { unsigned _sp = 0; while (cond) { __builtin_amdgcn_s_sleep(1); \
    if ((++_sp & 255u) == 0u) { if (xb_ld(&(bar)[XB_TMO])) break; if (_sp > XB_SPIN_CAP) { atomicAdd(&(bar)[XB_TMO], 1u); break; } } } } while (0)
struct XcdBarrier { unsigned* bar; unsigned x; volatile LAS unsigned* st; };
__device__ __forceinline__ XcdBarrier xcd_barrier_post(unsigned* bar, volatile LAS unsigned* st) {
    XcdBarrier b; b.bar = bar; b.x = xb_xcc_id(); b.st = st;
    if (threadIdx.x == 0) (void)xb_add(&bar[XB_XCNT(b.x)], 1u);
    return b;
}
__device__ __forceinline__ void xcd_barrier_complete(unsigned* bar, unsigned x, unsigned& nloc, unsigned& nx) {
    const unsigned G = gridDim.x * gridDim.y * gridDim.z;
    unsigned sum, cnt, mine, sp = 0u;
    for (;;) {
        sum = 0u; cnt = 0u; mine = 0u;
#pragma unroll
        for (unsigned j = 0; j < 16; ++j) { const unsigned c = xb_ld(&bar[XB_XCNT(j)]); sum += c; cnt += (c > 0u) ? 1u : 0u; mine = (j == x) ? c : mine; }
        if (sum == G) break;
        __builtin_amdgcn_s_sleep(1);
        if ((++sp & 255u) == 0u) { if (xb_ld(&bar[XB_TMO])) break; if (sp > XB_SPIN_CAP) { atomicAdd(&bar[XB_TMO], 1u); break; } }
    }
    nloc = mine > 0u ? mine : 1u; nx = cnt > 0u ? cnt : 1u;
}
__device__ __forceinline__ void xcd_barrier(const XcdBarrier& b) {
    asm volatile("s_waitcnt vmcnt(0)" ::: "memory");
    __syncthreads();
    if (threadIdx.x == 0) {
        unsigned* bar = b.bar;
        __builtin_amdgcn_s_waitcnt(0);
        unsigned nloc = b.st[0], nx = b.st[1];
        if (nloc == 0u) { xcd_barrier_complete(bar, b.x, nloc, nx); b.st[0] = nloc; b.st[1] = nx; }
        const unsigned old = xb_add(&bar[XB_XSUB(b.x)], 1u);
        const unsigned gen = old / nloc;
        if (old + 1u == (gen + 1u) * nloc) {
            __builtin_amdgcn_fence(__ATOMIC_RELEASE, "agent");
            asm volatile("s_waitcnt vmcnt(0)" ::: "memory");
            const unsigned og = xb_add(&bar[XB_TOP], 1u);
            const unsigned tg = og / nx;
            if (og + 1u == (tg + 1u) * nx) xb_add(&bar[XB_TOPGEN], 1u);
            else XB_SPIN(xb_ld(&bar[XB_TOPGEN]) == tg, bar);
            __builtin_amdgcn_fence(__ATOMIC_ACQUIRE, "agent");
            xb_add(&bar[XB_XGEN(b.x)], 1u);
            asm volatile("s_waitcnt vmcnt(0)" ::: "memory");
        } else {
            XB_SPIN(xb_ld(&bar[XB_XGEN(b.x)]) == gen, bar);
            __builtin_amdgcn_fence(__ATOMIC_ACQUIRE, "agent");
            asm volatile("s_waitcnt vmcnt(0)" ::: "memory");
        }
    }
    __syncthreads();
}

__global__ void __launch_bounds__(NTHR, 2) fwd_mega(Params p) {
    cg::grid_group grid = cg::this_grid();
    unsigned char* ws = p.ws;
    bf16_t* WT = (bf16_t*)(ws + WS_WT); const float* tab = (const float*)(ws + WS_TAB);
    bf16_t* HB0 = (bf16_t*)(ws + WS_HB); bf16_t* HB1 = (bf16_t*)(ws + WS_HB1);
    float* SSQ0 = (float*)(ws + WS_SSQ); float* SSQ1 = SSQ0 + (size_t)MG * 16; float* SSQ2 = SSQ1 + (size_t)MG * 16;
    bf16_t* Z = (bf16_t*)(ws + WS_Z); bf16_t* MIX = (bf16_t*)(ws + WS_MIX); bf16_t* HID = (bf16_t*)(ws + WS_HID);
    bf16_t* PB = (bf16_t*)(ws + WS_PB); bf16_t* PL = (bf16_t*)(ws + WS_PLE);
    float* GS = (float*)(ws + WS_GS); float* GD = (float*)(ws + WS_GD); float* RS = (float*)(ws + WS_RS);
    float* lgam = (float*)(g_lds + LDS_BYTES - 64);

#ifndef NO_P0
    phase_weights(p);
#endif
    unsigned* barw = (unsigned*)(ws + WS_BAR);
    volatile LAS unsigned* bst = (volatile LAS unsigned*)(g_lds + LDS_BYTES - 32);
    if (blockIdx.x == 0) for (int i = threadIdx.x; i < XCD_BAR_WORDS; i += NTHR) barw[i] = 0u;
    if (threadIdx.x < 2) bst[threadIdx.x] = 0u;
    grid.sync();
    const XcdBarrier xb = xcd_barrier_post(barw, bst);
#pragma unroll 1
    for (int g = 0; g < NGROUPS; ++g) {
        const int S = (g == 0) ? 16384 : 2048;
        float* H = p.out + (size_t)g * MG * D;
#ifndef NO_PI
        phase_init(p, g);
#endif
        xcd_barrier(xb);
#pragma unroll 1
        for (int l = 0; l < NLAYER; ++l) {
            const bf16_t* W = WT + (size_t)l * W_LAYER;
            { const int t8 = opaque_tid(); if (t8 < 8) { const float x = p.ret_decay_raw[l * 8 + t8]; lgam[t8] = fminf(x, 0.f) - __logf(1.0f + __expf(-fabsf(x))); } }
            __syncthreads();
            { EpiIn e{Z, SSQ0, p.attn_q_norm + l * 64, p.attn_k_norm + l * 64, p.gla_gate_bias + l * 256, tab, S - 1};
#ifndef NO_P1
#ifndef REP_P1
#define REP_P1 1
#endif
              gemm_phase(HB0, D, W + WO_IN, D, MG, ZW, D, e);
#if REP_P1 > 1
              xcd_barrier(xb); gemm_phase(HB0, D, W + WO_IN, D, MG, ZW, D, e);
#endif
#endif
 }
            xcd_barrier(xb);
#ifndef REP_MIX
#define REP_MIX 1
#endif
            for (int rep_mix = 0; rep_mix < REP_MIX; ++rep_mix) {
            { const int nA = 1024, nG = NCH, nR = 2 * NCR;
#ifndef NO_AT
              if ((gridDim.x & 7) == 0) {
                  const int per = nA / 8, slots = gridDim.x / 8;
                  for (int k = blockIdx.x / 8; k < per; k += slots) attn_item(Z, MIX, S, per * (blockIdx.x & 7) + k);
              } else { for (int it = blockIdx.x; it < nA; it += gridDim.x) attn_item(Z, MIX, S, it); }
#endif
              for (int it = nA + blockIdx.x; it < nA + nG + nR; it += gridDim.x) {
#ifndef NO_G1
                  if (it >= nA && it < nA + nG) gla1_item(Z, GS, GD, it - nA);
#endif
#ifndef NO_R1
                  if (it >= nA + nG) ret1_item(Z, RS, lgam, it - nA - nG);
#endif
              } }
            xcd_barrier(xb);
#ifndef NO_P3
            phase_scan(GS, GD, RS, lgam, S);
#endif
            xcd_barrier(xb);
            { for (int it = blockIdx.x; it < NCH + NCR; it += gridDim.x) {
#ifndef NO_G3
                  if (it < NCH) gla3_item(Z, GS, MIX, p.gla_out_norm + l * 256, it);
#endif
#ifndef NO_R3
                  if (it >= NCH) ret3_item(Z, RS, MIX, p.ret_out_norm + l * 256, lgam, it - NCH);
#endif
              } }
            xcd_barrier(xb);
            }
#ifndef NO_P5
            { EpiRes e{HB0, HB1, SSQ1}; gemm_phase(MIX, D, W + WO_OUT, D, MG, D, D, e); }
#endif
            xcd_barrier(xb);
#ifndef NO_P6
            { EpiMlpIn e{HID, SSQ1}; gemm_phase(HB1, D, W + WO_MI, D, MG, DFF, D, e); }
#endif
#ifndef NO_P6B
            { EpiPlain e{PB, D}; gemm_phase(PL + (size_t)l * MG * PLE, PLE, W + WO_PP, PLE, MG, D, PLE, e); }
#endif
            xcd_barrier(xb);
#ifndef NO_P7
            { EpiRes e{HB1, HB1, SSQ2}; gemm_phase(HID, DFF, W + WO_MO, DFF, MG, D, DFF, e); }
#endif
            xcd_barrier(xb);
#ifndef NO_P9
            { EpiPeGate e{H, HB1, HB0, SSQ0, SSQ2, PB, l == NLAYER - 1}; gemm_phase(HB1, D, W + WO_PG, D, MG, D, D, e); }
#endif
            xcd_barrier(xb);
        }
    }
}

extern "C" void kernel_launch(void* const* d_in, const int* in_sizes, int n_in, void* d_out, int out_size, void* d_ws, size_t ws_size, hipStream_t stream) {
    static int grid_blocks = 0;
    if (!grid_blocks) {
        int dev = 0, cus = 0, per_cu = 0;
        hipGetDevice(&dev);
        hipDeviceGetAttribute(&cus, hipDeviceAttributeMultiprocessorCount, dev);
        hipFuncSetAttribute((const void*)fwd_mega, hipFuncAttributeMaxDynamicSharedMemorySize, LDS_BYTES);
        hipOccupancyMaxActiveBlocksPerMultiprocessor(&per_cu, (const void*)fwd_mega, NTHR, LDS_BYTES);
        if (per_cu < 1) per_cu = 1;
        grid_blocks = cus * 1;
        if (ws_size < WS_END) fprintf(stderr, "kernel_launch: workspace too small: %zu < %zu\n", ws_size, (size_t)WS_END);
    }
    Params p{};
    p.x_prompt = (const float*)d_in[0]; p.x_sample = (const float*)d_in[1]; p.p_prompt = (const float*)d_in[2]; p.p_sample = (const float*)d_in[3];
    p.ln_mix = (const float*)d_in[4]; p.w_in = (const float*)d_in[5]; p.attn_q_norm = (const float*)d_in[6]; p.attn_k_norm = (const float*)d_in[7];
    p.gla_gate_up = (const float*)d_in[8]; p.gla_gate_bias = (const float*)d_in[9]; p.gla_out_norm = (const float*)d_in[10]; p.ret_decay_raw = (const float*)d_in[11];
    p.ret_out_norm = (const float*)d_in[12]; p.w_out = (const float*)d_in[13]; p.ln_mlp = (const float*)d_in[14]; p.w_mlp_in = (const float*)d_in[15]; p.w_mlp_out = (const float*)d_in[16];
    p.ln_pe = (const float*)d_in[17]; p.w_pe_gate = (const float*)d_in[18]; p.w_pe_proj = (const float*)d_in[19];
    p.out = (float*)d_out; p.ws = (unsigned char*)d_ws;
    void* args[] = {&p};
    hipError_t e = hipLaunchCooperativeKernel((const void*)fwd_mega, dim3(grid_blocks), dim3(NTHR), args, LDS_BYTES, stream);
    if (e != hipSuccess) fprintf(stderr, "cooperative launch failed: %s (grid %d)\n", hipGetErrorString(e), grid_blocks);
}
```

Before: 9.252 ms.

## Add register epilogue with next-tile prefetch for MLP-in GEMM, bf16 scan states

The MLP-in GEMM gets a transposed-MFMA path whose epilogue writes squared-ReLU results straight from registers, using per-row rstd values cached in LDS. It also prefetches the next tile's first K-slab during the epilogue, and the MLP-in weights are permuted at packing time to match the new output order. The input-projection epilogue is specialised per column block through templates, and the GLA and retention chunk states plus the scan now use bf16 in place of fp32, halving that traffic. The bf16 state storage lowers the precision of the recurrent states.

```diff
diff --git a/kernel.hip b/kernel.hip
--- a/kernel.hip
+++ b/kernel.hip
@@ -96,8 +96,8 @@
     pm = fm + ((wgid % nig) % gsz); pn = (wgid % nig) / gsz; return true;
 }
 
-template <class Epi>
-__device__ __forceinline__ void gemm_tile(const bf16_t* __restrict__ A, int lda, const bf16_t* __restrict__ Bt, int ldb, int K, int brow, int bcol, const Epi& epi) {
+template <bool TR, class Epi>
+__device__ __forceinline__ void gemm_tile(const bf16_t* __restrict__ A, int lda, const bf16_t* __restrict__ Bt, int ldb, int K, int brow, int bcol, const Epi& epi, int parity, bool pre, int nbrow, int nbcol) {
     const int tid = opaque_tid();
     bf16_t* shm = (bf16_t*)g_lds;
 #define SA(b, h) (shm + ((b) * 2 + (h)) * HT)
@@ -112,7 +112,8 @@
     dst[n][k] = *reinterpret_cast<const bf16x8*>((char*)SB(b, h) + lds_byte(wc * 32 + n * 16 + fr, k * 32 + fq * 8))
 #define MMA(ai, bj, At, Bt_) do { __builtin_amdgcn_s_setprio(1); \
     for (int m = 0; m < 4; ++m) for (int n = 0; n < 2; ++n) for (int k = 0; k < 2; ++k) \
-      acc[ai][bj][m][n] = __builtin_amdgcn_mfma_f32_16x16x32_bf16(At[m][k], Bt_[n][k], acc[ai][bj][m][n], 0, 0, 0); \
+      acc[ai][bj][m][n] = TR ? __builtin_amdgcn_mfma_f32_16x16x32_bf16(Bt_[n][k], At[m][k], acc[ai][bj][m][n], 0, 0, 0) \
+                            : __builtin_amdgcn_mfma_f32_16x16x32_bf16(At[m][k], Bt_[n][k], acc[ai][bj][m][n], 0, 0, 0); \
     __builtin_amdgcn_s_setprio(0); } while (0)
 #define WAIT_V(n) asm volatile("s_waitcnt vmcnt(" #n ")" ::: "memory")
 #define WAIT_L(n) asm volatile("s_waitcnt lgkmcnt(" #n ")" ::: "memory")
@@ -126,10 +127,15 @@
     const __amdgpu_buffer_rsrc_t rsB = __builtin_amdgcn_make_buffer_rsrc((void*)Bt, (short)0, 0x7ffffff0, 0x00020000);
     unsigned offA[2], offB[2];
     for (int _i = 0; _i < 2; ++_i) { int _r, _c; stage_rc(tid * 16 + _i * 8192, _r, _c); offA[_i] = (unsigned)(_r * lda + _c) * 2u; offB[_i] = (unsigned)(_r * ldb + _c) * 2u; }
+    if (!(TR && pre)) {
     STAGE(SB(0, 0), Bt, ldb, bcol, 0); STAGE(SA(0, 0), A, lda, brow, 0);
     STAGE(SB(0, 1), Bt, ldb, bcol + HALF, 0); STAGE(SA(0, 1), A, lda, brow + HALF, 0);
+    }
+    float* RT = (float*)(g_lds + 131072 + (parity & 1) * 1024);
+    if (TR) { if (tid < 256) RT[tid] = epi.rstd_row(brow + tid); }
     if (wr == 1) BAR;
-    WAIT_V(4); BAR;
+    if (TR && pre) { WAIT_V(8); } else { WAIT_V(4); }
+    BAR;
     STAGE(SB(1, 0), Bt, ldb, bcol, 1); STAGE(SA(1, 0), A, lda, brow, 1); STAGE(SB(1, 1), Bt, ldb, bcol + HALF, 1);
     WAIT_V(6); BAR;
 #pragma unroll 1
@@ -159,6 +165,15 @@
       LDB(B1, 1, 1); WAIT_V(0); BAR; WAIT_L(0); MMA(0, 1, At, B1); BAR;
       LDA(At, 1, 1); BAR; WAIT_L(0); MMA(1, 0, At, B0); MMA(1, 1, At, B1); BAR; }
     if (wr == 0) BAR;
+    if (TR && nbrow >= 0) {
+        STAGE(SB(0, 0), Bt, ldb, nbcol, 0); STAGE(SA(0, 0), A, lda, nbrow, 0);
+        STAGE(SB(0, 1), Bt, ldb, nbcol + HALF, 0); STAGE(SA(0, 1), A, lda, nbrow + HALF, 0);
+        asm volatile("" ::: "memory"); SCHED;
+    }
+    if (TR) {
+        epi.regs(acc, RT, brow, bcol, wr, wc, fr, fq);
+        return;
+    }
     float* ep = (float*)g_lds;
     __syncthreads();
 #pragma unroll
@@ -176,12 +191,7 @@
         __syncthreads();
         int lane_e = tid & 63; asm volatile("" : "+v"(lane_e));
         const int row0 = brow + ai * HALF + wid * 16;
-        const float rsv = epi.begin(row0, lane_e);
-#pragma unroll 4
-        for (int i = 0; i < 16; ++i) {
-            const f32x4 v = *(const f32x4*)(ep + (wid * 16 + i) * 260 + 4 * lane_e);
-            epi.row(v, row0 + i, bcol + 4 * lane_e, lane_e, __shfl(rsv, 4 * i));
-        }
+        epi.rows(ep, wid, lane_e, row0, bcol);
     }
     __syncthreads();
 #undef SA
@@ -192,15 +202,26 @@
 #undef MMA
 }
 
+template <bool TR, class Epi>
+__device__ __forceinline__ void gemm_phase_t(const bf16_t* A, int lda, const bf16_t* Bt, int ldb, int M, int N, int K, const Epi& epi) {
+    const int nM = M / BM, nN = N / BM;
+    int pm, pn; bool have = tile_of((int)blockIdx.x, nM, nN, pm, pn), pre = false;
+    for (int i = 0; have; ++i) {
+        int npm = 0, npn = 0; const bool nhave = tile_of((i + 1) * (int)gridDim.x + (int)blockIdx.x, nM, nN, npm, npn);
+        gemm_tile<TR>(A, lda, Bt, ldb, K, pm * BM, pn * BM, epi, i, pre, (TR && nhave) ? npm * BM : -1, npn * BM);
+        pre = TR && nhave; pm = npm; pn = npn; have = nhave;
+    }
+    if (TR) __syncthreads();
+}
 template <class Epi>
-__device__ __forceinline__ void gemm_phase(const bf16_t* A, int lda, const bf16_t* Bt, int ldb, int M, int N, int K, const Epi& epi) {
-    const int nM = M / BM, nN = N / BM;
-    for (int i = 0;; ++i) {
-        int pm, pn; if (!tile_of(i * (int)gridDim.x + (int)blockIdx.x, nM, nN, pm, pn)) break;
-        gemm_tile(A, lda, Bt, ldb, K, pm * BM, pn * BM, epi);
-    }
-}
-
+__device__ __forceinline__ void gemm_phase(const bf16_t* A, int lda, const bf16_t* Bt, int ldb, int M, int N, int K, const Epi& epi) { gemm_phase_t<false>(A, lda, Bt, ldb, M, N, K, epi); }
+
+__device__ __forceinline__ float row_rstd(const float* ssq, int row) {
+    const f32x4* p = (const f32x4*)(ssq + (size_t)row * 16);
+    const f32x4 a = p[0], b = p[1], c = p[2], d = p[3];
+    const float s = ((a.x + a.y) + (a.z + a.w)) + ((b.x + b.y) + (b.z + b.w)) + ((c.x + c.y) + (c.z + c.w)) + ((d.x + d.y) + (d.z + d.w));
+    return rsqrtf(s * (1.0f / D) + EPS);
+}
 __device__ __forceinline__ float rstd16(const float* ssq, int row0, int lane) {
     const f32x4 q = *(const f32x4*)(ssq + (size_t)(row0 + (lane >> 2)) * 16 + 4 * (lane & 3));
     float s = (q.x + q.y) + (q.z + q.w); s += __shfl_xor(s, 1); s += __shfl_xor(s, 2);
@@ -209,51 +230,73 @@
 __device__ __forceinline__ float seg_sum16(float s) { s += __shfl_xor(s, 1); s += __shfl_xor(s, 2); s += __shfl_xor(s, 4); s += __shfl_xor(s, 8); return s; }
 __device__ __forceinline__ void st4_bf16(bf16_t* d, float a, float b, float c, float e) { u32x2 w; w.x = cvt_pk_bf16(a, b); w.y = cvt_pk_bf16(c, e); *(u32x2*)d = w; }
 
+template <class E> __device__ __forceinline__ void epi_rows_generic(const E& e, const float* ep, int wid, int lane, int row0, int bcol) {
+    const float rsv = e.begin(row0, lane);
+#pragma unroll 4
+    for (int i = 0; i < 16; ++i) {
+        const f32x4 v = *(const f32x4*)(ep + (wid * 16 + i) * 260 + 4 * lane);
+        e.row(v, row0 + i, bcol + 4 * lane, lane, __shfl(rsv, 4 * i));
+    }
+}
+
 struct EpiIn {
     bf16_t* Z; const float* ssq; const float* qn; const float* kn; const float* gbias; const float* tab; int smask;
-    __device__ __forceinline__ float begin(int row0, int lane) const { return rstd16(ssq, row0, lane); }
-    __device__ __forceinline__ void row(f32x4 v, int row, int col, int lane, float rstd) const {
-        const int pos = row & smask, c = col & 63, sl = lane & 15;
-        bf16_t* dst = Z + (size_t)row * ZW + col;
-        if (col < ZC_AV) {
-            const bool isq = col < ZC_AK;
-            const f32x4 gn = *(const f32x4*)((isq ? qn : kn) + c);
-            const float ss = seg_sum16((v.x * v.x + v.y * v.y) + (v.z * v.z + v.w * v.w));
-            const float r = rsqrtf(ss * rstd * rstd * (1.0f / 64) + EPS) * rstd * (isq ? 0.125f : 1.0f);
-            v.x *= r * gn.x; v.y *= r * gn.y; v.z *= r * gn.z; v.w *= r * gn.w;
-            f32x4 pv; pv.x = __shfl_xor(v.x, 2); pv.y = __shfl_xor(v.y, 2); pv.z = __shfl_xor(v.z, 2); pv.w = __shfl_xor(v.w, 2);
-            if (sl < 4) {
-                const float* cs = tab + (size_t)pos * 80 + 2 * (c & 7);
+    __device__ __forceinline__ float rstd_row(int) const { return 0.f; }
+    __device__ __forceinline__ void regs(const f32x4 (&)[2][2][4][2], const float*, int, int, int, int, int, int) const {}
+    template <int T> __device__ __forceinline__ void rows_t(const float* ep, int wid, int lane, int row0, int bcol) const {
+        const float rsv = rstd16(ssq, row0, lane);
+        const int col = bcol + 4 * lane, c = col & 63, sl = lane & 15;
+        f32x4 gn = {1.f, 1.f, 1.f, 1.f}, bb = {0.f, 0.f, 0.f, 0.f};
+        if (T == 0) gn = *(const f32x4*)(qn + c);
+        if (T == 1) gn = *(const f32x4*)(kn + c);
+        if (T == 4) bb = *(const f32x4*)(gbias + (col - ZC_GF));
+        const bool rot = (T <= 1) ? (sl < 4) : true;
+        const float sgn = (T <= 1) ? (sl < 2 ? -1.f : 1.f) : (sl < 8 ? -1.f : 1.f);
+        const int toff = (T <= 1) ? 2 * (c & 7) : 16 + 2 * (c & 31);
+        const float psc = (T == 2) ? ((col >= ZC_BQ && col < ZC_BK) ? 0.17677669529663687f : 1.0f) : (T == 0 ? 0.125f * 1.4426950408889634f : (T == 6 ? 0.125f : 1.0f));
+#pragma unroll 4
+        for (int i = 0; i < 16; ++i) {
+            f32x4 v = *(const f32x4*)(ep + (wid * 16 + i) * 260 + 4 * lane);
+            const int row = row0 + i; const float rstd = __shfl(rsv, 4 * i);
+            bf16_t* dst = Z + (size_t)row * ZW + col;
+            if (T == 0 || T == 1 || T == 5 || T == 6) {
+                const float* cs = tab + (size_t)(row & smask) * 80 + toff;
                 const f32x4 t0 = *(const f32x4*)cs, t1 = *(const f32x4*)(cs + 4);
-                if (sl < 2) { v.x = v.x * t0.x - pv.x * t0.y; v.y = v.y * t0.z - pv.y * t0.w; v.z = v.z * t1.x - pv.z * t1.y; v.w = v.w * t1.z - pv.w * t1.w; }
-                else        { v.x = v.x * t0.x + pv.x * t0.y; v.y = v.y * t0.z + pv.y * t0.w; v.z = v.z * t1.x + pv.z * t1.y; v.w = v.w * t1.z + pv.w * t1.w; }
+                float r = rstd * psc;
+                if (T <= 1) { const float ss = seg_sum16((v.x * v.x + v.y * v.y) + (v.z * v.z + v.w * v.w)); r *= rsqrtf(ss * rstd * rstd * (1.0f / 64) + EPS); }
+                v.x *= r * gn.x; v.y *= r * gn.y; v.z *= r * gn.z; v.w *= r * gn.w;
+                f32x4 pv;
+                if (T <= 1) { pv.x = __shfl_xor(v.x, 2); pv.y = __shfl_xor(v.y, 2); pv.z = __shfl_xor(v.z, 2); pv.w = __shfl_xor(v.w, 2); }
+                else        { pv.x = __shfl_xor(v.x, 8); pv.y = __shfl_xor(v.y, 8); pv.z = __shfl_xor(v.z, 8); pv.w = __shfl_xor(v.w, 8); }
+                const float nx = v.x * t0.x + sgn * pv.x * t0.y, ny = v.y * t0.z + sgn * pv.y * t0.w, nz = v.z * t1.x + sgn * pv.z * t1.y, nw = v.w * t1.z + sgn * pv.w * t1.w;
+                st4_bf16(dst, rot ? nx : v.x, rot ? ny : v.y, rot ? nz : v.z, rot ? nw : v.w);
+            } else if (T == 4) {
+                float x[4] = {v.x * rstd + bb.x, v.y * rstd + bb.y, v.z * rstd + bb.z, v.w * rstd + bb.w}; unsigned short hb[4];
+#pragma unroll
+                for (int k = 0; k < 4; ++k) { const float ls = fminf(x[k], 0.f) - __logf(1.0f + __expf(-fabsf(x[k]))); const _Float16 hv = (_Float16)(ls * 0.0625f); hb[k] = __builtin_bit_cast(unsigned short, hv); }
+                u32x2 w; w.x = hb[0] | ((unsigned)hb[1] << 16); w.y = hb[2] | ((unsigned)hb[3] << 16);
+                *(u32x2*)dst = w;
+            } else {
+                const float sc = rstd * psc;
+                st4_bf16(dst, v.x * sc, v.y * sc, v.z * sc, v.w * sc);
             }
-            st4_bf16(dst, v.x, v.y, v.z, v.w);
-        } else if (col >= ZC_GF && col < ZC_CQ) {
-            const f32x4 bb = *(const f32x4*)(gbias + (col - ZC_GF));
-            float x[4] = {v.x * rstd + bb.x, v.y * rstd + bb.y, v.z * rstd + bb.z, v.w * rstd + bb.w}; unsigned short hb[4];
-#pragma unroll
-            for (int i = 0; i < 4; ++i) { const float ls = fminf(x[i], 0.f) - __logf(1.0f + __expf(-fabsf(x[i]))); const _Float16 hv = (_Float16)(ls * 0.0625f); hb[i] = __builtin_bit_cast(unsigned short, hv); }
-            u32x2 w; w.x = hb[0] | ((unsigned)hb[1] << 16); w.y = hb[2] | ((unsigned)hb[3] << 16);
-            *(u32x2*)dst = w;
-        } else if (col >= ZC_CQ && col < ZC_CV) {
-            const float sc = rstd * ((col >= ZC_CK) ? 0.125f : 1.0f);
-            v.x *= sc; v.y *= sc; v.z *= sc; v.w *= sc;
-            f32x4 pv; pv.x = __shfl_xor(v.x, 8); pv.y = __shfl_xor(v.y, 8); pv.z = __shfl_xor(v.z, 8); pv.w = __shfl_xor(v.w, 8);
-            const float* cs = tab + (size_t)pos * 80 + 16 + 2 * (c & 31);
-            const f32x4 t0 = *(const f32x4*)cs, t1 = *(const f32x4*)(cs + 4);
-            if (sl < 8) { v.x = v.x * t0.x - pv.x * t0.y; v.y = v.y * t0.z - pv.y * t0.w; v.z = v.z * t1.x - pv.z * t1.y; v.w = v.w * t1.z - pv.w * t1.w; }
-            else        { v.x = v.x * t0.x + pv.x * t0.y; v.y = v.y * t0.z + pv.y * t0.w; v.z = v.z * t1.x + pv.z * t1.y; v.w = v.w * t1.z + pv.w * t1.w; }
-            st4_bf16(dst, v.x, v.y, v.z, v.w);
-        } else {
-            const float sc = rstd * ((col >= ZC_BQ && col < ZC_BK) ? 0.17677669529663687f : 1.0f);
-            st4_bf16(dst, v.x * sc, v.y * sc, v.z * sc, v.w * sc);
         }
+    }
+    __device__ __forceinline__ void rows(const float* ep, int wid, int lane, int row0, int bcol) const {
+        if (bcol < ZC_AK) rows_t<0>(ep, wid, lane, row0, bcol);
+        else if (bcol < ZC_AV) rows_t<1>(ep, wid, lane, row0, bcol);
+        else if (bcol == ZC_GF) rows_t<4>(ep, wid, lane, row0, bcol);
+        else if (bcol == ZC_CQ) rows_t<5>(ep, wid, lane, row0, bcol);
+        else if (bcol == ZC_CK) rows_t<6>(ep, wid, lane, row0, bcol);
+        else rows_t<2>(ep, wid, lane, row0, bcol);
     }
 };
 
 struct EpiRes {
     const bf16_t* HBin; bf16_t* HBout; float* ssq;
+    __device__ __forceinline__ float rstd_row(int) const { return 0.f; }
+    __device__ __forceinline__ void regs(const f32x4 (&)[2][2][4][2], const float*, int, int, int, int, int, int) const {}
+    __device__ __forceinline__ void rows(const float* ep, int wid, int lane, int row0, int bcol) const { epi_rows_generic(*this, ep, wid, lane, row0, bcol); }
     __device__ __forceinline__ float begin(int, int) const { return 0.f; }
     __device__ __forceinline__ void row(f32x4 v, int row, int col, int lane, float) const {
         const u32x2 hw = *(const u32x2*)(HBin + (size_t)row * D + col);
@@ -268,6 +311,24 @@
 
 struct EpiMlpIn {
     bf16_t* HID; const float* ssq;
+    __device__ __forceinline__ float rstd_row(int row) const { return row_rstd(ssq, row); }
+    __device__ __forceinline__ void regs(const f32x4 (&acc)[2][2][4][2], const float* RT, int brow, int bcol, int wr, int wc, int fr, int fq) const {
+#pragma unroll
+        for (int ai = 0; ai < 2; ++ai)
+#pragma unroll
+            for (int m = 0; m < 4; ++m) {
+                const int rl = ai * HALF + wr * 64 + m * 16 + fr; const float rstd = RT[rl];
+                bf16_t* dst = HID + (size_t)(brow + rl) * DFF + bcol + wc * 32 + 8 * fq;
+#pragma unroll
+                for (int bj = 0; bj < 2; ++bj) { float t[8];
+#pragma unroll
+                    for (int n = 0; n < 2; ++n)
+#pragma unroll
+                        for (int j = 0; j < 4; ++j) { const float x = fmaxf(acc[ai][bj][m][n][j] * rstd, 0.f); t[4 * n + j] = x * x; }
+                    *(bf16x8*)(dst + bj * HALF) = pack8(t); }
+            }
+    }
+    __device__ __forceinline__ void rows(const float* ep, int wid, int lane, int row0, int bcol) const { epi_rows_generic(*this, ep, wid, lane, row0, bcol); }
     __device__ __forceinline__ float begin(int row0, int lane) const { return rstd16(ssq, row0, lane); }
     __device__ __forceinline__ void row(f32x4 v, int row, int col, int, float rstd) const {
         const float a = fmaxf(v.x * rstd, 0.f), b = fmaxf(v.y * rstd, 0.f), c = fmaxf(v.z * rstd, 0.f), e = fmaxf(v.w * rstd, 0.f);
@@ -277,12 +338,18 @@
 
 struct EpiPlain {
     bf16_t* O; int ldo;
+    __device__ __forceinline__ float rstd_row(int) const { return 0.f; }
+    __device__ __forceinline__ void regs(const f32x4 (&)[2][2][4][2], const float*, int, int, int, int, int, int) const {}
+    __device__ __forceinline__ void rows(const float* ep, int wid, int lane, int row0, int bcol) const { epi_rows_generic(*this, ep, wid, lane, row0, bcol); }
     __device__ __forceinline__ float begin(int, int) const { return 0.f; }
     __device__ __forceinline__ void row(f32x4 v, int row, int col, int, float) const { st4_bf16(O + (size_t)row * ldo + col, v.x, v.y, v.z, v.w); }
 };
 
 struct EpiPeGate {
     float* Hout; const bf16_t* HBin; bf16_t* HBout; float* ssq_out; const float* ssq_in; const bf16_t* PB; int write_f32;
+    __device__ __forceinline__ float rstd_row(int) const { return 0.f; }
+    __device__ __forceinline__ void regs(const f32x4 (&)[2][2][4][2], const float*, int, int, int, int, int, int) const {}
+    __device__ __forceinline__ void rows(const float* ep, int wid, int lane, int row0, int bcol) const { epi_rows_generic(*this, ep, wid, lane, row0, bcol); }
     __device__ __forceinline__ float begin(int row0, int lane) const { return rstd16(ssq_in, row0, lane); }
     __device__ __forceinline__ void row(f32x4 v, int row, int col, int lane, float rstd) const {
         const u32x2 pw = *(const u32x2*)(PB + (size_t)row * D + col);
@@ -337,7 +404,8 @@
             transpose_item(W + WO_OUT, D, (r / 16) * 64, (r % 16) * 64, [&](int k, int c) -> float { return w[(size_t)k * D + c]; }); continue; }
         r -= I_OUT;
         if (r < I_MI) { const float* w = p.w_mlp_in + (size_t)l * D * DFF; const float* g = p.ln_mlp + l * D;
-            transpose_item(W + WO_MI, D, (r / 64) * 64, (r % 64) * 64, [&](int k, int c) -> float { return w[(size_t)k * DFF + c] * g[k]; }); continue; }
+            transpose_item(W + WO_MI, D, (r / 64) * 64, (r % 64) * 64, [&](int k, int c) -> float { const int rho = c & 31; const int cc = (c & ~31) + 8 * ((rho & 15) >> 2) + 4 * (rho >> 4) + (rho & 3);
+                return w[(size_t)k * DFF + cc] * g[k]; }); continue; }
         r -= I_MI;
         if (r < I_MO) { const float* w = p.w_mlp_out + (size_t)l * DFF * D;
             transpose_item(W + WO_MO, DFF, (r / 16) * 64, (r % 16) * 64, [&](int k, int c) -> float { return w[(size_t)k * D + c]; }); continue; }
@@ -407,17 +475,18 @@
 }
 __device__ __forceinline__ bf16x8 attn_softmax_step(const f32x4& sA, const f32x4& sB, int cb, int cq, int ncls, int g, float& m, float& lsum, f32x4 (&O)[4]) {
     float s[8]; bool ok[8];
-#pragma unroll
-    for (int j = 0; j < 8; ++j) { const int c = cb + 8 * g + j; const int dd = c - cq;
-        ok[j] = (c >= 0) && (c < ncls) && (dd <= 64) && (dd >= -64);
+    const int c0v = cb + 8 * g, d0 = c0v - cq + 64;
+#pragma unroll
+    for (int j = 0; j < 8; ++j) {
+        ok[j] = ((unsigned)(c0v + j) < (unsigned)ncls) && ((unsigned)(d0 + j) <= 128u);
         s[j] = ok[j] ? (j < 4 ? sA[j] : sB[j - 4]) : -1e30f; }
     float mx = fmaxf(fmaxf(fmaxf(s[0], s[1]), fmaxf(s[2], s[3])), fmaxf(fmaxf(s[4], s[5]), fmaxf(s[6], s[7])));
     mx = fmaxf(mx, __shfl_xor(mx, 16)); mx = fmaxf(mx, __shfl_xor(mx, 32));
-    const float mn = fmaxf(m, mx), alpha = __expf(m - mn);
+    const float mn = fmaxf(m, mx), alpha = __builtin_amdgcn_exp2f(m - mn);
     m = mn;
     float pj[8], ps_ = 0.f;
 #pragma unroll
-    for (int j = 0; j < 8; ++j) { pj[j] = ok[j] ? __expf(s[j] - mn) : 0.f; ps_ += pj[j]; }
+    for (int j = 0; j < 8; ++j) { pj[j] = ok[j] ? __builtin_amdgcn_exp2f(s[j] - mn) : 0.f; ps_ += pj[j]; }
     lsum = lsum * alpha + ps_;
 #pragma unroll
     for (int nbk = 0; nbk < 4; ++nbk) O[nbk] *= alpha;
@@ -546,7 +615,7 @@
         for (int i = 31; i >= 0; --i) { run += cum[i]; cum[i] = run; } }
 }
 
-__device__ __forceinline__ void gla1_item(const bf16_t* __restrict__ Z, float* __restrict__ GS, float* __restrict__ GD, int ci) {
+__device__ __forceinline__ void gla1_item(const bf16_t* __restrict__ Z, bf16_t* __restrict__ GS, float* __restrict__ GD, int ci) {
     const int tid = opaque_tid();
     __syncthreads();
     const int wave = tid >> 6, lane = tid & 63, qi = lane & 15, g = lane >> 4;
@@ -573,19 +642,17 @@
 #pragma unroll
         for (int eb = 0; eb < 4; ++eb) { const bf16x8 af = gather8(Vt + ((size_t)h * 64 + 32 * ks + 8 * g) * 68 + 16 * eb , 68, qi);
 #pragma unroll
-            for (int kb = 0; kb < 2; ++kb) acc[eb][kb] = MFMA16(af, bfr[kb], acc[eb][kb]); }
-    }
-    float* dst = GS + (((size_t)dir * NCH + ci) * 4 + h) * 2048;
+            for (int kb = 0; kb < 2; ++kb) acc[eb][kb] = MFMA16(bfr[kb], af, acc[eb][kb]); }
+    }
+    bf16_t* dst = GS + (((size_t)dir * NCH + ci) * 4 + h) * 2048;
 #pragma unroll
     for (int eb = 0; eb < 4; ++eb)
 #pragma unroll
-        for (int kb = 0; kb < 2; ++kb)
-#pragma unroll
-            for (int i = 0; i < 4; ++i) dst[(16 * eb + 4 * g + i) * 32 + 16 * kb + qi] = acc[eb][kb][i];
-    __syncthreads();
-}
-
-__device__ __forceinline__ void gla3_item(const bf16_t* __restrict__ Z, const float* __restrict__ GS, bf16_t* __restrict__ MIX, const float* __restrict__ gnorm, int ci) {
+        for (int kb = 0; kb < 2; ++kb) st4_bf16(dst + (16 * eb + qi) * 32 + 16 * kb + 4 * g, acc[eb][kb].x, acc[eb][kb].y, acc[eb][kb].z, acc[eb][kb].w);
+    __syncthreads();
+}
+
+__device__ __forceinline__ void gla3_item(const bf16_t* __restrict__ Z, const bf16_t* __restrict__ GS, bf16_t* __restrict__ MIX, const float* __restrict__ gnorm, int ci) {
     const int tid = opaque_tid();
     __syncthreads();
     const int wave = tid >> 6, lane = tid & 63, qi = lane & 15, g = lane >> 4;
@@ -601,10 +668,10 @@
     __syncthreads();
     const int h = wave >> 1;
     const float* cF = CUM + (size_t)(h * 2 + 0) * 64 * 32; const float* cB = CUM + (size_t)(h * 2 + 1) * 64 * 32;
-    const float* sF = GS + (((size_t)0 * NCH + ci) * 4 + h) * 2048; const float* sB = GS + (((size_t)1 * NCH + ci) * 4 + h) * 2048;
+    const bf16_t* sF = GS + (((size_t)0 * NCH + ci) * 4 + h) * 2048; const bf16_t* sB = GS + (((size_t)1 * NCH + ci) * 4 + h) * 2048;
     bf16x8 SFf[4], SBf[4];
 #pragma unroll
-    for (int eb = 0; eb < 4; ++eb) { SFf[eb] = ld8f_pack(sF + (16 * eb + qi) * 32 + 8 * g); SBf[eb] = ld8f_pack(sB + (16 * eb + qi) * 32 + 8 * g); }
+    for (int eb = 0; eb < 4; ++eb) { SFf[eb] = *(const bf16x8*)(sF + (16 * eb + qi) * 32 + 8 * g); SBf[eb] = *(const bf16x8*)(sB + (16 * eb + qi) * 32 + 8 * g); }
     bf16x8 KFf[2][2], KBf[2][2];
 #pragma unroll
     for (int sg = 0; sg < 2; ++sg)
@@ -660,7 +727,7 @@
     __syncthreads();
 }
 
-__device__ __forceinline__ void ret1_item(const bf16_t* __restrict__ Z, float* __restrict__ RS, const float* __restrict__ lgam, int item) {
+__device__ __forceinline__ void ret1_item(const bf16_t* __restrict__ Z, bf16_t* __restrict__ RS, const float* __restrict__ lgam, int item) {
     const int tid = opaque_tid();
     __syncthreads();
     const int wave = tid >> 6, lane = tid & 63, qi = lane & 15, g = lane >> 4;
@@ -692,19 +759,17 @@
 #pragma unroll
         for (int ebi = 0; ebi < 2; ++ebi) { const bf16x8 af = gather8(Vt + ((size_t)hh * 128 + 32 * ks + 8 * g) * 68 + 16 * (2 * eh + ebi) , 68, qi);
 #pragma unroll
-            for (int db = 0; db < 4; ++db) acc[ebi][db] = MFMA16(af, bfr[db], acc[ebi][db]); }
-    }
-    float* dst = RS + (((size_t)dir * NCR + ci) * 4 + head) * 4096;
+            for (int db = 0; db < 4; ++db) acc[ebi][db] = MFMA16(bfr[db], af, acc[ebi][db]); }
+    }
+    bf16_t* dst = RS + (((size_t)dir * NCR + ci) * 4 + head) * 4096;
 #pragma unroll
     for (int ebi = 0; ebi < 2; ++ebi)
 #pragma unroll
-        for (int db = 0; db < 4; ++db)
-#pragma unroll
-            for (int i = 0; i < 4; ++i) dst[(16 * (2 * eh + ebi) + 4 * g + i) * 64 + 16 * db + qi] = acc[ebi][db][i];
-    __syncthreads();
-}
-
-__device__ __forceinline__ void ret3_item(const bf16_t* __restrict__ Z, const float* __restrict__ RS, bf16_t* __restrict__ MIX, const float* __restrict__ rnorm, const float* __restrict__ lgam, int ci) {
+        for (int db = 0; db < 4; ++db) st4_bf16(dst + (16 * (2 * eh + ebi) + qi) * 64 + 16 * db + 4 * g, acc[ebi][db].x, acc[ebi][db].y, acc[ebi][db].z, acc[ebi][db].w);
+    __syncthreads();
+}
+
+__device__ __forceinline__ void ret3_item(const bf16_t* __restrict__ Z, const bf16_t* __restrict__ RS, bf16_t* __restrict__ MIX, const float* __restrict__ rnorm, const float* __restrict__ lgam, int ci) {
     const int tid = opaque_tid();
     __syncthreads();
     const int wave = tid >> 6, lane = tid & 63, qi = lane & 15, g = lane >> 4;
@@ -714,11 +779,11 @@
     __syncthreads();
     const int h = wave >> 1;
     const float lg0 = lgam[h], lg1 = lgam[4 + h];
-    const float* rF = RS + (((size_t)0 * NCR + ci) * 4 + h) * 4096; const float* rB = RS + (((size_t)1 * NCR + ci) * 4 + h) * 4096;
+    const bf16_t* rF = RS + (((size_t)0 * NCR + ci) * 4 + h) * 4096; const bf16_t* rB = RS + (((size_t)1 * NCR + ci) * 4 + h) * 4096;
     bf16x8 RF[4][2], RB[4][2];
 #pragma unroll
-    for (int eb = 0; eb < 4; ++eb) { const float* pf = rF + (16 * eb + qi) * 64 + 8 * g; const float* pb = rB + (16 * eb + qi) * 64 + 8 * g;
-        RF[eb][0] = ld8f_pack(pf); RF[eb][1] = ld8f_pack(pf + 32); RB[eb][0] = ld8f_pack(pb); RB[eb][1] = ld8f_pack(pb + 32); }
+    for (int eb = 0; eb < 4; ++eb) { const bf16_t* pf = rF + (16 * eb + qi) * 64 + 8 * g; const bf16_t* pb = rB + (16 * eb + qi) * 64 + 8 * g;
+        RF[eb][0] = *(const bf16x8*)pf; RF[eb][1] = *(const bf16x8*)(pf + 32); RB[eb][0] = *(const bf16x8*)pb; RB[eb][1] = *(const bf16x8*)(pb + 32); }
 #pragma unroll 1
     for (int tbi = 0; tbi < 4; ++tbi) {
         const int t = 16 * (4 * (wave & 1) + tbi) + qi;
@@ -769,27 +834,28 @@
     __syncthreads();
 }
 
-__device__ __forceinline__ void phase_scan(float* __restrict__ GS, const float* __restrict__ GD, float* __restrict__ RS, const float* __restrict__ lgam, int S) {
+__device__ __forceinline__ void phase_scan(bf16_t* __restrict__ GS, const float* __restrict__ GD, bf16_t* __restrict__ RS, const float* __restrict__ lgam, int S) {
     const int tid = opaque_tid();
     const int lgn = (S == 16384) ? 1 : 4, nseq = 1 << lgn, ncg = S / 64, ncr = S / 128;
     const int gtid = blockIdx.x * NTHR + tid, gth = gridDim.x * NTHR;
-    const int n_gla = 2 * nseq * 4 * 2048, n_ret = 2 * nseq * 4 * 4096;
+    const int n_gla = 2 * nseq * 4 * 1024, n_ret = 2 * nseq * 4 * 2048;
     for (int idx = gtid; idx < n_gla + n_ret; idx += gth) {
         if (idx < n_gla) {
-            const int el = idx & 2047, hh = (idx >> 11) & 3, sq = (idx >> 13) & (nseq - 1), dir = (idx >> 13) >> lgn, kk = el & 31;
-            float st = 0.f;
+            const int el = 2 * (idx & 1023), hh = (idx >> 10) & 3, sq = (idx >> 12) & (nseq - 1), dir = (idx >> 12) >> lgn, kk = el & 31;
+            float s0 = 0.f, s1 = 0.f;
 #pragma unroll 16
             for (int i = 0; i < ncg; ++i) { const int c = dir ? ncg - 1 - i : i; const size_t cgi = (size_t)sq * ncg + c;
-                float* a = GS + (((size_t)dir * NCH + cgi) * 4 + hh) * 2048 + el; const float dec = GD[(((size_t)dir * NCH + cgi) * 4 + hh) * 32 + kk];
-                const float tmp = *a; *a = st; st = dec * st + tmp; }
+                unsigned* a = (unsigned*)(GS + (((size_t)dir * NCH + cgi) * 4 + hh) * 2048 + el);
+                const f32x2_t dec = *(const f32x2_t*)(GD + (((size_t)dir * NCH + cgi) * 4 + hh) * 32 + kk);
+                const unsigned tmp = *a; *a = cvt_pk_bf16(s0, s1); s0 = dec.x * s0 + bflo(tmp); s1 = dec.y * s1 + bfhi(tmp); }
         } else {
-            const int j = idx - n_gla; const int el = j & 4095, hh = (j >> 12) & 3, sq = (j >> 14) & (nseq - 1), dir = (j >> 14) >> lgn;
+            const int j = idx - n_gla; const int el = 2 * (j & 2047), hh = (j >> 11) & 3, sq = (j >> 13) & (nseq - 1), dir = (j >> 13) >> lgn;
             const float dec = __expf(128.f * lgam[dir * 4 + hh]);
-            float st = 0.f;
+            float s0 = 0.f, s1 = 0.f;
 #pragma unroll 16
             for (int i = 0; i < ncr; ++i) { const int c = dir ? ncr - 1 - i : i; const size_t cgi = (size_t)sq * ncr + c;
-                float* a = RS + (((size_t)dir * NCR + cgi) * 4 + hh) * 4096 + el;
-                const float tmp = *a; *a = st; st = dec * st + tmp; }
+                unsigned* a = (unsigned*)(RS + (((size_t)dir * NCR + cgi) * 4 + hh) * 4096 + el);
+                const unsigned tmp = *a; *a = cvt_pk_bf16(s0, s1); s0 = dec * s0 + bflo(tmp); s1 = dec * s1 + bfhi(tmp); }
         }
     }
 }
@@ -864,7 +930,7 @@
     float* SSQ0 = (float*)(ws + WS_SSQ); float* SSQ1 = SSQ0 + (size_t)MG * 16; float* SSQ2 = SSQ1 + (size_t)MG * 16;
     bf16_t* Z = (bf16_t*)(ws + WS_Z); bf16_t* MIX = (bf16_t*)(ws + WS_MIX); bf16_t* HID = (bf16_t*)(ws + WS_HID);
     bf16_t* PB = (bf16_t*)(ws + WS_PB); bf16_t* PL = (bf16_t*)(ws + WS_PLE);
-    float* GS = (float*)(ws + WS_GS); float* GD = (float*)(ws + WS_GD); float* RS = (float*)(ws + WS_RS);
+    bf16_t* GS = (bf16_t*)(ws + WS_GS); float* GD = (float*)(ws + WS_GD); bf16_t* RS = (bf16_t*)(ws + WS_RS);
     float* lgam = (float*)(g_lds + LDS_BYTES - 64);
 
 #ifndef NO_P0
@@ -940,7 +1006,7 @@
 #endif
             xcd_barrier(xb);
 #ifndef NO_P6
-            { EpiMlpIn e{HID, SSQ1}; gemm_phase(HB1, D, W + WO_MI, D, MG, DFF, D, e); }
+            { EpiMlpIn e{HID, SSQ1}; gemm_phase_t<true>(HB1, D, W + WO_MI, D, MG, DFF, D, e); }
 #endif
 #ifndef NO_P6B
             { EpiPlain e{PB, D}; gemm_phase(PL + (size_t)l * MG * PLE, PLE, W + WO_PP, PLE, MG, D, PLE, e); }
```

New measurement: 8.927 ms. 1.04x faster.
